# Kernel tuning notes

Hardware: AMD Instinct MI355X
Metric: run time of the kernel (lower is better)

Reference implementation:

```python
"""Hybrid autoregressive decoder layer with parallel head groups (Hymba-style integration).

Each layer is two adaLN-modulated, post-normalised (DeepNorm) residual sub-layers:
  1) token mixing: one combined input projection whose columns are partitioned among
     head group A = DeepSeek sparse attention (lightning indexer, causal top-k key selection,
        gathered multi-query attention with T5 relative-position bias), and
     head group B = multi-head latent attention (low-rank q and kv, decoupled rotary key);
     group outputs are concatenated over heads and mapped by one output projection;
  2) channel mixing: gated MLP with a causal depthwise width-3 convolution on the gate
     branch between the up-projection and the SiLU.
  x <- LayerNorm(alpha * x + (1 + gate(c)) * sublayer(x * (1 + scale(c)) + shift(c)))
Inputs: x (B,S,D) f32, c (B,D) f32, positions (B,S) int32, per-layer weights stacked on a
leading DEPTH axis, rel_bias (32, A_HEADS) shared by all layers.
Output: (B,S,D).
"""
import math
import jax
import jax.numpy as jnp
from jax import lax
import numpy as np

D_MODEL = 4096
BATCH = 4
SEQ = 2048
DEPTH = 1

A_HEAD_DIM = 128
A_HEADS = D_MODEL // (2 * A_HEAD_DIM)
IDX_HEADS = 32
IDX_HEAD_DIM = 128
IDX_ROPE_DIM = 64
TOPK_MAX = 256
V_HEAD_DIM = 128
B_HEADS = D_MODEL // (2 * V_HEAD_DIM)
Q_LORA_RANK = 1024
KV_LORA_RANK = 512
QK_NOPE_DIM = 128
QK_ROPE_DIM = 64
D_FF = 11008
CONV_WIDTH = 3
REL_BUCKETS = 32
REL_MAX_DIST = 128
ROPE_THETA = 10000.0
Q_BLOCK = 128
LN_EPS = 1e-5
RMS_EPS = 1e-6
NEG_INF = -1e30
DEEPNORM_ALPHA = (2 * DEPTH) ** 0.25
DEEPNORM_BETA = (8 * DEPTH) ** -0.25
MIX_WIDTH = A_HEADS * A_HEAD_DIM + B_HEADS * V_HEAD_DIM
IN_SPLITS = (A_HEADS * A_HEAD_DIM, A_HEAD_DIM, A_HEAD_DIM,
             IDX_HEADS * IDX_HEAD_DIM, IDX_HEAD_DIM, IDX_HEADS,
             Q_LORA_RANK, KV_LORA_RANK, QK_ROPE_DIM)
IN_WIDTH = sum(IN_SPLITS)
SPLIT_POINTS = [int(v) for v in np.cumsum(IN_SPLITS)[:-1]]


def layer_norm(x, g, b):
    xf = x.astype(jnp.float32)
    mu = jnp.mean(xf, axis=-1, keepdims=True)
    var = jnp.mean(jnp.square(xf - mu), axis=-1, keepdims=True)
    y = (xf - mu) * lax.rsqrt(var + LN_EPS)
    return (y * g.astype(jnp.float32) + b.astype(jnp.float32)).astype(x.dtype)


def rms_norm(x, g):
    xf = x.astype(jnp.float32)
    y = xf * lax.rsqrt(jnp.mean(jnp.square(xf), axis=-1, keepdims=True) + RMS_EPS)
    return (y * g.astype(jnp.float32)).astype(x.dtype)


def rope(x, pos):
    half = x.shape[-1] // 2
    freqs = ROPE_THETA ** (-jnp.arange(half, dtype=jnp.float32) / half)
    ang = pos.astype(jnp.float32)[:, :, None] * freqs
    cos = jnp.cos(ang)[:, :, None, :].astype(x.dtype)
    sin = jnp.sin(ang)[:, :, None, :].astype(x.dtype)
    x1, x2 = x[..., :half], x[..., half:]
    return jnp.concatenate([x1 * cos - x2 * sin, x1 * sin + x2 * cos], axis=-1)


def rel_bucket(rel):
    n = jnp.maximum(rel, 0)
    max_exact = REL_BUCKETS // 2
    nf = jnp.maximum(n, 1).astype(jnp.float32)
    large = max_exact + (jnp.log(nf / max_exact) / math.log(REL_MAX_DIST / max_exact)
                         * (REL_BUCKETS - max_exact)).astype(jnp.int32)
    large = jnp.minimum(large, REL_BUCKETS - 1)
    return jnp.where(n < max_exact, n, large)


def dsa_attention(q, k, v, iq, ik, iw, pos, rel_bias):
    B_, S = q.shape[0], q.shape[1]
    topk = min(TOPK_MAX, S // 4)
    nope = IDX_HEAD_DIM - IDX_ROPE_DIM
    iq = jnp.concatenate([iq[..., :nope], rope(iq[..., nope:], pos)], axis=-1)
    ik_h = ik[:, :, None, :]
    ik = jnp.concatenate([ik_h[..., :nope], rope(ik_h[..., nope:], pos)], axis=-1)[:, :, 0, :]
    iw = iw * (IDX_HEADS ** -0.5)
    idx_scale = IDX_HEAD_DIM ** -0.5
    att_scale = A_HEAD_DIM ** -0.5
    key_idx = jnp.arange(S)
    gather = jax.vmap(lambda arr, ii: arr[ii])

    def block(i):
        t0 = i * Q_BLOCK
        qb = lax.dynamic_slice_in_dim(q, t0, Q_BLOCK, axis=1)
        iqb = lax.dynamic_slice_in_dim(iq, t0, Q_BLOCK, axis=1)
        iwb = lax.dynamic_slice_in_dim(iw, t0, Q_BLOCK, axis=1)
        posb = lax.dynamic_slice_in_dim(pos, t0, Q_BLOCK, axis=1)
        tq = t0 + jnp.arange(Q_BLOCK)
        causal = key_idx[None, :] <= tq[:, None]
        dots = jnp.einsum('bthd,bsd->bths', iqb, ik, preferred_element_type=jnp.float32) * idx_scale
        score = jnp.einsum('bths,bth->bts', jax.nn.relu(dots), iwb.astype(jnp.float32))
        score = jnp.where(causal[None], score, NEG_INF)
        _, sel = lax.top_k(score, topk)
        valid = sel <= tq[None, :, None]
        k_sel = gather(k, sel)
        v_sel = gather(v, sel)
        pos_sel = gather(pos, sel)
        bias = rel_bias[rel_bucket(posb[:, :, None] - pos_sel)]
        logits = jnp.einsum('bthd,btkd->bhtk', qb, k_sel, preferred_element_type=jnp.float32) * att_scale
        logits = logits + jnp.transpose(bias, (0, 3, 1, 2)).astype(jnp.float32)
        logits = jnp.where(valid[:, None], logits, NEG_INF)
        p = jax.nn.softmax(logits, axis=-1).astype(v.dtype)
        return jnp.einsum('bhtk,btkd->bthd', p, v_sel)

    out = lax.map(block, jnp.arange(S // Q_BLOCK))
    return jnp.moveaxis(out, 0, 1).reshape(B_, S, A_HEADS * A_HEAD_DIM)


def mla_attention(q_lat, kv_lat, k_rope, pos, q_norm_g, w_uq, kv_norm_g, w_ukv):
    B_, S = q_lat.shape[0], q_lat.shape[1]
    q = (rms_norm(q_lat, q_norm_g) @ w_uq).reshape(B_, S, B_HEADS, QK_NOPE_DIM + QK_ROPE_DIM)
    q = jnp.concatenate([q[..., :QK_NOPE_DIM], rope(q[..., QK_NOPE_DIM:], pos)], axis=-1)
    kv = (rms_norm(kv_lat, kv_norm_g) @ w_ukv).reshape(B_, S, B_HEADS, QK_NOPE_DIM + V_HEAD_DIM)
    k_r = jnp.broadcast_to(rope(k_rope[:, :, None, :], pos), (B_, S, B_HEADS, QK_ROPE_DIM))
    k = jnp.concatenate([kv[..., :QK_NOPE_DIM], k_r], axis=-1)
    v = kv[..., QK_NOPE_DIM:]
    scale = (QK_NOPE_DIM + QK_ROPE_DIM) ** -0.5
    key_idx = jnp.arange(S)

    def block(i):
        t0 = i * Q_BLOCK
        qb = lax.dynamic_slice_in_dim(q, t0, Q_BLOCK, axis=1)
        tq = t0 + jnp.arange(Q_BLOCK)
        logits = jnp.einsum('bthd,bshd->bhts', qb, k, preferred_element_type=jnp.float32) * scale
        logits = jnp.where((key_idx[None, :] <= tq[:, None])[None, None], logits, NEG_INF)
        p = jax.nn.softmax(logits, axis=-1).astype(v.dtype)
        return jnp.einsum('bhts,bshd->bthd', p, v)

    out = lax.map(block, jnp.arange(S // Q_BLOCK))
    return jnp.moveaxis(out, 0, 1).reshape(B_, S, B_HEADS * V_HEAD_DIM)


def causal_dwconv(h, w, b):
    S = h.shape[1]
    hp = jnp.pad(h, ((0, 0), (CONV_WIDTH - 1, 0), (0, 0)))
    out = b
    for j in range(CONV_WIDTH):
        out = out + w[j] * hp[:, j:j + S]
    return out


def conv_glu_ffn(u, w_gate, w_up, conv_w, conv_b, w_down):
    g = causal_dwconv(u @ w_gate, conv_w, conv_b)
    return (jax.nn.silu(g) * (u @ w_up)) @ w_down


def setup_inputs(seed: int = 0) -> dict:
    key = jax.random.key(seed)
    ks = jax.random.split(key, 24)
    f32 = jnp.float32
    L = DEPTH

    def nrm(k, shape, scale):
        return jax.random.normal(k, shape, f32) * scale

    x = nrm(ks[0], (BATCH, SEQ, D_MODEL), 1.0)
    c = nrm(ks[1], (BATCH, D_MODEL), 1.0)
    positions = (jax.random.randint(ks[2], (BATCH, 1), 0, 1024, dtype=jnp.int32)
                 + jnp.arange(SEQ, dtype=jnp.int32)[None, :])
    w_ada = nrm(ks[3], (L, D_MODEL, 6 * D_MODEL), 0.1 * D_MODEL ** -0.5)
    b_ada = nrm(ks[4], (L, 6 * D_MODEL), 0.01)
    col_scale = np.ones((IN_WIDTH,), np.float32)
    v_off = IN_SPLITS[0] + IN_SPLITS[1]
    col_scale[v_off:v_off + A_HEAD_DIM] = DEEPNORM_BETA
    w_in = nrm(ks[5], (L, D_MODEL, IN_WIDTH), D_MODEL ** -0.5) * jnp.asarray(col_scale)
    rel_bias = nrm(ks[6], (REL_BUCKETS, A_HEADS), 0.5)
    q_norm_g = 1.0 + nrm(ks[7], (L, Q_LORA_RANK), 0.02)
    w_uq = nrm(ks[8], (L, Q_LORA_RANK, B_HEADS * (QK_NOPE_DIM + QK_ROPE_DIM)), Q_LORA_RANK ** -0.5)
    kv_norm_g = 1.0 + nrm(ks[9], (L, KV_LORA_RANK), 0.02)
    w_uk = nrm(ks[10], (L, KV_LORA_RANK, B_HEADS, QK_NOPE_DIM), KV_LORA_RANK ** -0.5)
    w_uv = nrm(ks[11], (L, KV_LORA_RANK, B_HEADS, V_HEAD_DIM), DEEPNORM_BETA * KV_LORA_RANK ** -0.5)
    w_ukv = jnp.concatenate([w_uk, w_uv], axis=-1).reshape(L, KV_LORA_RANK, B_HEADS * (QK_NOPE_DIM + V_HEAD_DIM))
    w_o = nrm(ks[12], (L, MIX_WIDTH, D_MODEL), DEEPNORM_BETA * MIX_WIDTH ** -0.5)
    ln1_g = 1.0 + nrm(ks[13], (L, D_MODEL), 0.02)
    ln1_b = nrm(ks[14], (L, D_MODEL), 0.02)
    w_gate = nrm(ks[15], (L, D_MODEL, D_FF), D_MODEL ** -0.5)
    w_up = nrm(ks[16], (L, D_MODEL, D_FF), DEEPNORM_BETA * D_MODEL ** -0.5)
    conv_w = nrm(ks[17], (L, CONV_WIDTH, D_FF), CONV_WIDTH ** -0.5)
    conv_b = nrm(ks[18], (L, D_FF), 0.02)
    w_down = nrm(ks[19], (L, D_FF, D_MODEL), DEEPNORM_BETA * D_FF ** -0.5)
    ln2_g = 1.0 + nrm(ks[20], (L, D_MODEL), 0.02)
    ln2_b = nrm(ks[21], (L, D_MODEL), 0.02)
    return {'x': x, 'c': c, 'positions': positions, 'w_ada': w_ada, 'b_ada': b_ada,
            'w_in': w_in, 'rel_bias': rel_bias, 'q_norm_g': q_norm_g, 'w_uq': w_uq,
            'kv_norm_g': kv_norm_g, 'w_ukv': w_ukv, 'w_o': w_o, 'ln1_g': ln1_g, 'ln1_b': ln1_b,
            'w_gate': w_gate, 'w_up': w_up, 'conv_w': conv_w, 'conv_b': conv_b,
            'w_down': w_down, 'ln2_g': ln2_g, 'ln2_b': ln2_b}


def reference(x, c, positions, w_ada, b_ada, w_in, rel_bias, q_norm_g, w_uq, kv_norm_g, w_ukv,
              w_o, ln1_g, ln1_b, w_gate, w_up, conv_w, conv_b, w_down, ln2_g, ln2_b):
    B_, S = x.shape[0], x.shape[1]
    c_act = jax.nn.silu(c)
    for l in range(DEPTH):
        mod = (c_act @ w_ada[l] + b_ada[l])[:, None, :]
        sh_a, sc_a, g_a, sh_f, sc_f, g_f = jnp.split(mod, 6, axis=-1)
        u = x * (1 + sc_a) + sh_a
        a_q, a_k, a_v, i_q, i_k, i_w, b_ql, b_kvl, b_kr = jnp.split(u @ w_in[l], SPLIT_POINTS, axis=-1)
        y_a = dsa_attention(a_q.reshape(B_, S, A_HEADS, A_HEAD_DIM), a_k, a_v,
                            i_q.reshape(B_, S, IDX_HEADS, IDX_HEAD_DIM), i_k, i_w,
                            positions, rel_bias)
        y_b = mla_attention(b_ql, b_kvl, b_kr, positions, q_norm_g[l], w_uq[l], kv_norm_g[l], w_ukv[l])
        mix = jnp.concatenate([y_a, y_b], axis=-1) @ w_o[l]
        x = layer_norm(DEEPNORM_ALPHA * x + (1 + g_a) * mix, ln1_g[l], ln1_b[l])
        u = x * (1 + sc_f) + sh_f
        y = conv_glu_ffn(u, w_gate[l], w_up[l], conv_w[l], conv_b[l], w_down[l])
        x = layer_norm(DEEPNORM_ALPHA * x + (1 + g_f) * y, ln2_g[l], ln2_b[l])
    return x
```

## Files before the change

### kernel.hip

```cpp
#include <hip/hip_runtime.h>
#include <cstdio>
#include <cstdint>

namespace pg8 {
#define PG8_LAS __attribute__((address_space(3)))
typedef unsigned short bf16_t;
typedef short bf16x8 __attribute__((ext_vector_type(8)));
typedef float f32x4 __attribute__((ext_vector_type(4)));
typedef unsigned u32x4 __attribute__((ext_vector_type(4)));
constexpr int BM = 256, BK = 64, HALF = 128, HTB = HALF * BK * 2  , STAGE_BYTES = 8 * HTB, NXCD = 8, WGM = 8;

__host__ __device__ __forceinline__ int lds_byte(int r, int c) { const int st = (r >> 4) * 2 + (c >> 5), rr = r & 15, cc = c & 31, ob = rr * 64 + cc * 2; return st * 1024 + (ob ^ (((ob >> 9) & 1) << 5)); }
__host__ __device__ __forceinline__ void stage_rc(int b, int& R, int& C) { const int st = b / 1024, sb = b % 1024, swz = sb ^ (((sb >> 9) & 1) << 5); R = (st >> 1) * 16 + swz / 64; C = (st & 1) * 32 + (swz % 64) / 2; }
__host__ __device__ __forceinline__ int perm32(int rho) { const int n = rho >> 4, i = rho & 15; return 8 * (i >> 2) + 4 * n + (i & 3); }

struct Unit { int pm, pn; };
struct Gemm { const bf16_t* A; const bf16_t* Bt; int lda, K; };
typedef int i32x4 __attribute__((ext_vector_type(4)));
typedef int i32x8 __attribute__((ext_vector_type(8)));
__device__ __forceinline__ i32x8 cat8(bf16x8 lo, bf16x8 hi) { return __builtin_shufflevector(__builtin_bit_cast(i32x4, lo), __builtin_bit_cast(i32x4, hi), 0, 1, 2, 3, 4, 5, 6, 7); }

struct StaticOrder {
    int nM, nN, nwg, G, c;
    __host__ __device__ void init(int M, int N, int G_, int c_) { nM = M / BM; nN = N / BM; nwg = nM * nN; G = G_; c = c_; }
    __host__ __device__ bool next(int i, Unit& u) const {
        const long L = (long)i * G + c; if (L >= nwg) return false;
        int wgid = (int)L; { const int q = nwg / NXCD, r = nwg % NXCD, xcd = wgid % NXCD, off = wgid / NXCD; wgid = (xcd < r ? xcd * (q + 1) : r * (q + 1) + (xcd - r) * q) + off; }
        const int nig = WGM * nN, gid = wgid / nig, fm = gid * WGM, gsz = (nM - fm) < WGM ? (nM - fm) : WGM;
        u.pm = fm + ((wgid % nig) % gsz); u.pn = (wgid % nig) / gsz; return true;
    }
    __device__ __forceinline__ void a_ready(const Unit&) const {}
    __device__ __forceinline__ void done(const Unit&) const {}
};

__device__ __forceinline__ unsigned cvt_pk_bf16(float lo, float hi) { unsigned r; asm volatile("v_cvt_pk_bf16_f32 %0, %1, %2" : "=v"(r) : "v"(lo), "v"(hi)); return r; }
__device__ __forceinline__ u32x4 pack8(const f32x4 v0, const f32x4 v1) { u32x4 w; w.x = cvt_pk_bf16(v0[0], v0[1]); w.y = cvt_pk_bf16(v0[2], v0[3]); w.z = cvt_pk_bf16(v1[0], v1[1]); w.w = cvt_pk_bf16(v1[2], v1[3]); return w; }
__device__ __forceinline__ void rope8(f32x4& v0, f32x4& v1, const float* rp) {
    const f32x4 c0 = *(const f32x4*)rp, c1 = *(const f32x4*)(rp + 4);
    float a, b;
    a = v0[0] * c0[0] - v0[1] * c0[1]; b = v0[0] * c0[1] + v0[1] * c0[0]; v0[0] = a; v0[1] = b;
    a = v0[2] * c0[2] - v0[3] * c0[3]; b = v0[2] * c0[3] + v0[3] * c0[2]; v0[2] = a; v0[3] = b;
    a = v1[0] * c1[0] - v1[1] * c1[1]; b = v1[0] * c1[1] + v1[1] * c1[0]; v1[0] = a; v1[1] = b;
    a = v1[2] * c1[2] - v1[3] * c1[3]; b = v1[2] * c1[3] + v1[3] * c1[2]; v1[2] = a; v1[3] = b;
}

struct EpiPlain {
    static constexpr bool PERM = true, AFTER_DRAIN = false;
    bf16_t* O; int ldc;
    __device__ __forceinline__ void operator()(const f32x4 (&acc)[2][2][4][2], const Unit& u, int wr, int wc, int fr, int fq) const {
        const int row0 = u.pm * BM + wr * 64 + fr, col0 = u.pn * BM + wc * 32 + 8 * fq;
#pragma unroll
        for (int ai = 0; ai < 2; ++ai)
#pragma unroll
            for (int m = 0; m < 4; ++m) { bf16_t* rowp = O + (size_t)(row0 + ai * HALF + m * 16) * ldc + col0;
#pragma unroll
                for (int bj = 0; bj < 2; ++bj) *(u32x4*)(rowp + bj * HALF) = pack8(acc[ai][bj][m][0], acc[ai][bj][m][1]); }
    }
};

struct EpiProj {
    static constexpr bool PERM = true, AFTER_DRAIN = false;
    bf16_t *AQ, *AKV, *IQ, *IKX, *QL, *KVL; float *IW, *RSQQ, *RSQK; const float* ROPE; bf16_t* KR2;
    __device__ __forceinline__ void operator()(const f32x4 (&acc)[2][2][4][2], const Unit& u, int wr, int wc, int fr, int fq) const {
        const int pn = u.pn; bf16_t* dst; int pitch, coff, kind = 0; unsigned ropemask = 0u;
        if (pn < 8) { dst = AQ; pitch = 2048; coff = pn * 256; }
        else if (pn == 8) { dst = AKV; pitch = 256; coff = 0; }
        else if (pn < 25) { dst = IQ; pitch = 4096; coff = (pn - 9) * 256; ropemask = 0xAu; }
        else if (pn == 25) { dst = IKX; pitch = 256; coff = 0; ropemask = 0x6u; kind = 3; }
        else if (pn < 30) { dst = QL; pitch = 1024; coff = (pn - 26) * 256; kind = 1; }
        else { dst = KVL; pitch = 512; coff = (pn - 30) * 256; kind = 2; }
        const int row0 = u.pm * BM + wr * 64 + fr, lc0 = wc * 32 + 8 * fq, i0 = 16 * (wc & 1) + 4 * fq;
#pragma unroll
        for (int ai = 0; ai < 2; ++ai)
#pragma unroll
            for (int m = 0; m < 4; ++m) {
                const int row = row0 + ai * HALF + m * 16; float ss = 0.f;
#pragma unroll
                for (int bj = 0; bj < 2; ++bj) {
                    f32x4 v0 = acc[ai][bj][m][0], v1 = acc[ai][bj][m][1];
                    if (pn < 8) { v0 = v0 * (0.08838834764831845f * 1.4426950408889634f); v1 = v1 * (0.08838834764831845f * 1.4426950408889634f); }
                    if ((ropemask >> (2 * bj + (wc >> 1))) & 1u) rope8(v0, v1, ROPE + ((size_t)row * 32 + i0) * 2);
                    if (kind == 1 || kind == 2) ss += (v0[0] * v0[0] + v0[1] * v0[1]) + (v0[2] * v0[2] + v0[3] * v0[3]) + (v1[0] * v1[0] + v1[1] * v1[1]) + (v1[2] * v1[2] + v1[3] * v1[3]);
                    if (kind == 3 && bj == 1 && wc == 2) { float* iw = IW + (size_t)row * 32 + 8 * fq; *(f32x4*)iw = v0; *(f32x4*)(iw + 4) = v1; }
                    if (kind == 3 && bj == 1 && wc < 2) *(u32x4*)(KR2 + (size_t)row * 2048 + lc0) = pack8(v0, v1);
                    if (kind == 1 || kind == 2) {
                        int w0 = 0, w1 = 0; w0 = __builtin_amdgcn_cvt_pk_fp8_f32(v0[0], v0[1], w0, false); w0 = __builtin_amdgcn_cvt_pk_fp8_f32(v0[2], v0[3], w0, true);
                        w1 = __builtin_amdgcn_cvt_pk_fp8_f32(v1[0], v1[1], w1, false); w1 = __builtin_amdgcn_cvt_pk_fp8_f32(v1[2], v1[3], w1, true);
                        typedef unsigned u32x2 __attribute__((ext_vector_type(2)));
                        *(u32x2*)((unsigned char*)dst + (size_t)row * pitch + coff + lc0 + bj * HALF) = (u32x2){(unsigned)w0, (unsigned)w1}; }
                    else *(u32x4*)(dst + (size_t)row * pitch + coff + lc0 + bj * HALF) = pack8(v0, v1);
                }
                if (kind == 1 || kind == 2) {
                    ss += __shfl_xor(ss, 16); ss += __shfl_xor(ss, 32);
                    if (fq == 0) { if (kind == 1) RSQQ[(size_t)row * 16 + (pn - 26) * 4 + wc] = ss; else RSQK[(size_t)row * 8 + (pn - 30) * 4 + wc] = ss; }
                }
            }
    }
};

template <bool ISQ> struct EpiUp {
    static constexpr bool PERM = true, AFTER_DRAIN = false;
    bf16_t* O; int ldc; const float* RSQ; const float* ROPE;
    __device__ __forceinline__ void operator()(const f32x4 (&acc)[2][2][4][2], const Unit& u, int wr, int wc, int fr, int fq) const {
        const int row0 = u.pm * BM + wr * 64 + fr, col0 = u.pn * BM + wc * 32 + 8 * fq, i0 = 16 * (wc & 1) + 4 * fq;
#pragma unroll
        for (int ai = 0; ai < 2; ++ai)
#pragma unroll
            for (int m = 0; m < 4; ++m) {
                const int row = row0 + ai * HALF + m * 16; float rs;
                if (ISQ) { const f32x4* p = (const f32x4*)(RSQ + (size_t)row * 16); const f32x4 a = p[0], b = p[1], c = p[2], d = p[3];
                    const float s = ((a[0] + a[1]) + (a[2] + a[3])) + ((b[0] + b[1]) + (b[2] + b[3])) + ((c[0] + c[1]) + (c[2] + c[3])) + ((d[0] + d[1]) + (d[2] + d[3]));
                    rs = (0.07216878364870322f * 1.4426950408889634f / 32.0f) / sqrtf(s * (1.0f / 1024.0f) + 1e-6f); }
                else { const f32x4* p = (const f32x4*)(RSQ + (size_t)row * 8); const f32x4 a = p[0], b = p[1];
                    const float s = ((a[0] + a[1]) + (a[2] + a[3])) + ((b[0] + b[1]) + (b[2] + b[3]));
                    rs = (1.0f / 16.0f) / sqrtf(s * (1.0f / 512.0f) + 1e-6f); }
#pragma unroll
                for (int bj = 0; bj < 2; ++bj) {
                    f32x4 v0 = acc[ai][bj][m][0] * rs, v1 = acc[ai][bj][m][1] * rs;
                    if (ISQ) { if ((4 * u.pn + 2 * bj + (wc >> 1)) % 3 == 2) rope8(v0, v1, ROPE + ((size_t)row * 32 + i0) * 2); }
                    *(u32x4*)(O + (size_t)row * ldc + col0 + bj * HALF) = pack8(v0, v1);
                }
            }
    }
};

struct EpiVT {
    static constexpr bool PERM = true, AFTER_DRAIN = false;
    bf16_t* O; const float* RSQ;
    __device__ __forceinline__ void operator()(const f32x4 (&acc)[2][2][4][2], const Unit& u, int wr, int wc, int fr, int fq) const {
        const int row0 = u.pm * BM + wr * 64 + fr, col0 = u.pn * BM + wc * 32 + 8 * fq;
        f32x4 rs[2][2];
#pragma unroll
        for (int bj = 0; bj < 2; ++bj)
#pragma unroll
            for (int e = 0; e < 8; ++e) { const f32x4* p = (const f32x4*)(RSQ + (size_t)(col0 + bj * HALF + e) * 8); const f32x4 a = p[0], b = p[1];
                const float s = ((a[0] + a[1]) + (a[2] + a[3])) + ((b[0] + b[1]) + (b[2] + b[3]));
                rs[bj][e >> 2][e & 3] = (1.0f / 16.0f) / sqrtf(s * (1.0f / 512.0f) + 1e-6f); }
#pragma unroll
        for (int ai = 0; ai < 2; ++ai)
#pragma unroll
            for (int m = 0; m < 4; ++m) { bf16_t* rowp = O + (size_t)(row0 + ai * HALF + m * 16) * 8192 + col0;
#pragma unroll
                for (int bj = 0; bj < 2; ++bj) *(u32x4*)(rowp + bj * HALF) = pack8(acc[ai][bj][m][0] * rs[bj][0], acc[ai][bj][m][1] * rs[bj][1]); }
    }
};

struct EpiZ {
    static constexpr bool PERM = false, AFTER_DRAIN = false;
    const float* R; float* Z; const float* gate; float alpha, ascale;
    __device__ __forceinline__ void operator()(const f32x4 (&acc)[2][2][4][2], const Unit& u, int wr, int wc, int fr, int fq) const {
        const int row0 = u.pm * BM + wr * 64 + fr, col0 = u.pn * BM + wc * 32 + 4 * fq;
        const float* gp = gate + (size_t)((u.pm * BM) >> 11) * 24576 + col0;
        f32x4 gv[2][2];
#pragma unroll
        for (int bj = 0; bj < 2; ++bj)
#pragma unroll
            for (int n = 0; n < 2; ++n) gv[bj][n] = (*(const f32x4*)(gp + bj * HALF + 16 * n) + 1.0f) * ascale;
#pragma unroll
        for (int ai = 0; ai < 2; ++ai)
#pragma unroll
            for (int m = 0; m < 4; ++m) { const size_t ro = (size_t)(row0 + ai * HALF + m * 16) * 4096 + col0;
#pragma unroll
                for (int bj = 0; bj < 2; ++bj)
#pragma unroll
                    for (int n = 0; n < 2; ++n) { const f32x4 r = *(const f32x4*)(R + ro + bj * HALF + 16 * n);
                        *(f32x4*)(Z + ro + bj * HALF + 16 * n) = r * alpha + gv[bj][n] * acc[ai][bj][m][n]; } }
    }
};

template <class Epi, class Sched, bool ALIGN_EPI = false, bool SP2 = false, bool FP8 = false>
__device__ __forceinline__ void gemm_phase(PG8_LAS unsigned char* lds, const Gemm g, const Sched& S, const Epi& E) {
    const int tid = threadIdx.x, wid = __builtin_amdgcn_readfirstlane(tid >> 6), lane = tid & 63, wr = wid >> 2, wc = wid & 3, fr = lane & 15, fq = lane >> 4;
    const int K = g.K, nt = K / BK, lda = g.lda;
    unsigned voffA[2], voffB[2];
#pragma unroll
    for (int i = 0; i < 2; ++i) { int R, C; stage_rc(tid * 16 + i * 8192, R, C); const int Rb = Epi::PERM ? ((R & ~31) + perm32(R & 31)) : R;
        voffA[i] = (unsigned)(R * lda + C) * 2u; voffB[i] = (unsigned)(Rb * K + C) * 2u; }
    const size_t kstep = (size_t)(BK * 2);
    const size_t hstep = (size_t)HALF * K * 2, hstepA = (size_t)HALF * lda * 2;
    const size_t tstep = 2 * hstep, tstepA = 2 * hstepA;
    const unsigned ldsw = (unsigned)wid * 1024u;
    const int aoff = lds_byte(wr * 64 + fr, fq * 8), boff = lds_byte(wc * 32 + fr, fq * 8);
#define PG8_SA(b, h) (((b) * 2 + (h)) * HTB)
#define PG8_SB(b, h) ((4 + (b) * 2 + (h)) * HTB)
#define PG8_STAGE(bufoff, gbase, voff) do { _Pragma("unroll") for (int _i = 0; _i < 2; ++_i) \
        __builtin_amdgcn_global_load_lds((const unsigned*)((const char*)(gbase) + (voff)[_i]), (PG8_LAS unsigned*)(lds + (bufoff) + ldsw + _i * 8192), 16, 0, 0); } while (0)
#define PG8_LDA(dst, b, h) do { if constexpr (FP8) { _Pragma("unroll") for (int m = 0; m < 4; ++m) dst##8[m] = __builtin_shufflevector(*(const PG8_LAS i32x4*)(lds + PG8_SA(b, h) + aoff + m * 2048), *(const PG8_LAS i32x4*)(lds + PG8_SA(b, h) + aoff + m * 2048 + 1024), 0, 1, 2, 3, 4, 5, 6, 7); } \
        else { _Pragma("unroll") for (int m = 0; m < 4; ++m) _Pragma("unroll") for (int k = 0; k < 2; ++k) dst[m][k] = *(const PG8_LAS bf16x8*)(lds + PG8_SA(b, h) + aoff + m * 2048 + k * 1024); } } while (0)
#define PG8_LDB(dst, b, h) do { if constexpr (FP8) { _Pragma("unroll") for (int n = 0; n < 2; ++n) dst##8[n] = __builtin_shufflevector(*(const PG8_LAS i32x4*)(lds + PG8_SB(b, h) + boff + n * 2048), *(const PG8_LAS i32x4*)(lds + PG8_SB(b, h) + boff + n * 2048 + 1024), 0, 1, 2, 3, 4, 5, 6, 7); } \
        else { _Pragma("unroll") for (int n = 0; n < 2; ++n) _Pragma("unroll") for (int k = 0; k < 2; ++k) dst[n][k] = *(const PG8_LAS bf16x8*)(lds + PG8_SB(b, h) + boff + n * 2048 + k * 1024); } } while (0)
#define PG8_MMA(ai, bj, At, Bt) do { __builtin_amdgcn_s_setprio(1); \
        if constexpr (FP8) { _Pragma("unroll") for (int m = 0; m < 4; ++m) _Pragma("unroll") for (int n = 0; n < 2; ++n) \
            asm volatile("v_mfma_f32_16x16x128_f8f6f4 %0, %1, %2, %0" : "+v"(acc[ai][bj][m][n]) : "v"(Bt##8[n]), "v"(At##8[m])); } \
        else { _Pragma("unroll") for (int m = 0; m < 4; ++m) _Pragma("unroll") for (int n = 0; n < 2; ++n) _Pragma("unroll") for (int k = 0; k < 2; ++k) \
            acc[ai][bj][m][n] = __builtin_amdgcn_mfma_f32_16x16x32_bf16(Bt[n][k], At[m][k], acc[ai][bj][m][n], 0, 0, 0); } \
        __builtin_amdgcn_s_setprio(0); } while (0)
#define PG8_WAIT_V(n) asm volatile("s_waitcnt vmcnt(" #n ")" ::: "memory")
#define PG8_WAIT_L(n) asm volatile("s_waitcnt lgkmcnt(" #n ")" ::: "memory")
#define PG8_BAR __builtin_amdgcn_s_barrier()
#define PG8_SCHED __builtin_amdgcn_sched_barrier(0)
    Unit cur, nxt; int ui = 0;
    if (!S.next(0, cur)) return;
    f32x4 acc[2][2][4][2];
#pragma unroll
    for (int a = 0; a < 2; ++a)
#pragma unroll
        for (int b = 0; b < 2; ++b)
#pragma unroll
            for (int m = 0; m < 4; ++m)
#pragma unroll
                for (int n = 0; n < 2; ++n) acc[a][b][m][n] = (f32x4){0.f, 0.f, 0.f, 0.f};
    bf16x8 At[4][2], B0[2][2], B1[2][2]; i32x8 At8[4], B08[2], B18[2];
    const char* cA = (const char*)g.A + (size_t)cur.pm * tstepA; const char* cB = (const char*)g.Bt + (size_t)cur.pn * tstep;
    S.a_ready(cur);
    if constexpr (SP2) {
        PG8_STAGE(PG8_SB(0, 0), cB, voffB); PG8_STAGE(PG8_SB(0, 1), cB + hstep, voffB); PG8_STAGE(PG8_SA(0, 0), cA, voffA); PG8_STAGE(PG8_SA(0, 1), cA + hstepA, voffA);
        if (wr == 1) PG8_BAR;
        PG8_WAIT_V(2); PG8_BAR;
        PG8_STAGE(PG8_SB(1, 0), cB + kstep, voffB); PG8_STAGE(PG8_SA(1, 0), cA + kstep, voffA); PG8_STAGE(PG8_SB(1, 1), cB + hstep + kstep, voffB);
        PG8_WAIT_V(6); PG8_BAR;
    } else {
        PG8_STAGE(PG8_SB(0, 0), cB, voffB); PG8_STAGE(PG8_SA(0, 0), cA, voffA); PG8_STAGE(PG8_SB(0, 1), cB + hstep, voffB); PG8_STAGE(PG8_SA(0, 1), cA + hstepA, voffA);
        if (wr == 1) PG8_BAR;
        PG8_WAIT_V(4); PG8_BAR;
        PG8_STAGE(PG8_SB(1, 0), cB + kstep, voffB); PG8_STAGE(PG8_SA(1, 0), cA + kstep, voffA); PG8_STAGE(PG8_SB(1, 1), cB + hstep + kstep, voffB);
        PG8_WAIT_V(6); PG8_BAR;
    }
    for (;;) {
        const bool has_next = S.next(ui + 1, nxt);
        const char* nA = has_next ? (const char*)g.A + (size_t)nxt.pm * tstepA : cA; const char* nB = has_next ? (const char*)g.Bt + (size_t)nxt.pn * tstep : cB;
        for (int t = 0; t < nt; t += 2) {
            const bool last = (t == nt - 2);
            const char* a1 = cA + (size_t)(t + 1) * kstep;
            const char* a2 = last ? nA : cA + (size_t)(t + 2) * kstep; const char* b2 = last ? nB : cB + (size_t)(t + 2) * kstep;
            const char* a3 = a2 + kstep; const char* b3 = b2 + kstep;
            if (last && has_next) S.a_ready(nxt);
            if constexpr (SP2) {
            PG8_LDB(B0, 0, 0); PG8_LDB(B1, 0, 1); PG8_SCHED; PG8_LDA(At, 0, 0); PG8_STAGE(PG8_SA(1, 1), a1 + hstepA, voffA);
            PG8_WAIT_V(8); PG8_WAIT_L(0); PG8_BAR; PG8_MMA(0, 0, At, B0); PG8_MMA(0, 1, At, B1); PG8_BAR; PG8_SCHED;
            PG8_LDA(At, 0, 1); PG8_STAGE(PG8_SB(0, 0), b2, voffB); PG8_STAGE(PG8_SB(0, 1), b2 + hstep, voffB); PG8_STAGE(PG8_SA(0, 0), a2, voffA);
            PG8_WAIT_V(8); PG8_WAIT_L(0); PG8_BAR; PG8_MMA(1, 0, At, B0); PG8_MMA(1, 1, At, B1); PG8_BAR; PG8_SCHED;
            PG8_LDB(B0, 1, 0); PG8_LDB(B1, 1, 1); PG8_SCHED; PG8_LDA(At, 1, 0); PG8_STAGE(PG8_SA(0, 1), a2 + hstepA, voffA);
            PG8_WAIT_V(8); PG8_WAIT_L(0); PG8_BAR; PG8_MMA(0, 0, At, B0); PG8_MMA(0, 1, At, B1); PG8_BAR; PG8_SCHED;
            PG8_LDA(At, 1, 1); PG8_STAGE(PG8_SB(1, 0), b3, voffB); PG8_STAGE(PG8_SB(1, 1), b3 + hstep, voffB); PG8_STAGE(PG8_SA(1, 0), a3, voffA);
            PG8_WAIT_V(8); PG8_WAIT_L(0); PG8_BAR; PG8_MMA(1, 0, At, B0); PG8_MMA(1, 1, At, B1); PG8_BAR; PG8_SCHED;
            } else {
            PG8_LDB(B0, 0, 0); PG8_SCHED; PG8_LDA(At, 0, 0); PG8_STAGE(PG8_SA(1, 1), a1 + hstepA, voffA);
            PG8_WAIT_L(8); PG8_BAR; PG8_WAIT_L(0); PG8_MMA(0, 0, At, B0); PG8_BAR; PG8_SCHED;
            PG8_LDB(B1, 0, 1); PG8_STAGE(PG8_SB(0, 0), b2, voffB);
            PG8_BAR; PG8_WAIT_L(0); PG8_MMA(0, 1, At, B1); PG8_BAR;
            PG8_LDA(At, 0, 1); PG8_STAGE(PG8_SA(0, 0), a2, voffA);
            PG8_BAR; PG8_WAIT_L(0); PG8_MMA(1, 0, At, B0); PG8_BAR; PG8_SCHED;
            PG8_STAGE(PG8_SB(0, 1), b2 + hstep, voffB);
            PG8_WAIT_V(6); PG8_BAR; PG8_MMA(1, 1, At, B1); PG8_BAR;
            PG8_LDB(B0, 1, 0); PG8_SCHED; PG8_LDA(At, 1, 0); PG8_STAGE(PG8_SA(0, 1), a2 + hstepA, voffA);
            PG8_WAIT_L(8); PG8_BAR; PG8_WAIT_L(0); PG8_MMA(0, 0, At, B0); PG8_BAR; PG8_SCHED;
            PG8_LDB(B1, 1, 1); PG8_STAGE(PG8_SB(1, 0), b3, voffB);
            PG8_BAR; PG8_WAIT_L(0); PG8_MMA(0, 1, At, B1); PG8_BAR;
            PG8_LDA(At, 1, 1); PG8_STAGE(PG8_SA(1, 0), a3, voffA);
            PG8_BAR; PG8_WAIT_L(0); PG8_MMA(1, 0, At, B0); PG8_BAR; PG8_SCHED;
            PG8_STAGE(PG8_SB(1, 1), b3 + hstep, voffB);
            PG8_WAIT_V(6); PG8_BAR; PG8_MMA(1, 1, At, B1); PG8_BAR;
            }
        }
        if constexpr (ALIGN_EPI) { if (wr == 0) PG8_BAR; }
        if constexpr (!Epi::AFTER_DRAIN) { E(acc, cur, wr, wc, fr, fq); S.done(cur); }
        if (!has_next) break;
#pragma unroll
        for (int a = 0; a < 2; ++a)
#pragma unroll
            for (int b = 0; b < 2; ++b)
#pragma unroll
                for (int m = 0; m < 4; ++m)
#pragma unroll
                    for (int n = 0; n < 2; ++n) acc[a][b][m][n] = (f32x4){0.f, 0.f, 0.f, 0.f};
        cur = nxt; cA = nA; cB = nB; ++ui;
        if constexpr (ALIGN_EPI) { if (wr == 1) PG8_BAR; }
    }
    PG8_WAIT_V(0);
    if constexpr (!ALIGN_EPI) { if (wr == 0) PG8_BAR; }
    PG8_BAR;
    if constexpr (Epi::AFTER_DRAIN) { E.fused(acc, cur, wr, wc, fr, fq, lds, wid, lane); S.done(cur); }
#undef PG8_SA
#undef PG8_SB
#undef PG8_STAGE
#undef PG8_LDA
#undef PG8_LDB
#undef PG8_MMA
#undef PG8_WAIT_V
#undef PG8_WAIT_L
#undef PG8_BAR
#undef PG8_SCHED
}
}
constexpr int NWAVES = 8;
constexpr int BATCH = 4, SEQ = 2048, D = 4096, M = BATCH * SEQ, FF = 11008, NIN = 8192  , NGU = 2 * FF;
constexpr int N_PHASES = 11;
#ifndef DSA_NAIVE
#define DSA_NAIVE 0
#endif
#ifndef MK_ONE_LAUNCH
#define MK_ONE_LAUNCH 1
#endif
constexpr float LN_EPS = 1e-5f, ALPHA = 1.189207115002721f;

constexpr size_t MiB = 1u << 20;
constexpr size_t WS_CTL = 0, CTL_ZERO_BYTES = 1 * MiB;
constexpr size_t WS_MOD = 1 * MiB, WS_ROPE = 2 * MiB, WS_RSQQ = 4 * MiB, WS_RSQK = 4 * MiB + 512 * 1024, WS_IW = 5 * MiB, WS_VTA = 6 * MiB;
constexpr size_t WS_WIN = 8 * MiB, WS_WUQ = 72 * MiB, WS_WUKV = 78 * MiB, WS_WO = 82 * MiB, WS_WGU = 114 * MiB, WS_WD = 286 * MiB;
constexpr size_t WS_U = 372 * MiB, WS_AQ = 436 * MiB, WS_AKV = 468 * MiB, WS_IQ = 472 * MiB, WS_IKX = 536 * MiB, WS_QL = 540 * MiB, WS_KVL = 556 * MiB;
constexpr size_t WS_QB = 564 * MiB, WS_KV = 612 * MiB, WS_KN = 612 * MiB, WS_VT = 644 * MiB, WS_SC = 676 * MiB, WS_MIX = 740 * MiB, WS_Z1 = 804 * MiB, WS_X1 = 932 * MiB;
constexpr size_t WS_GU = 436 * MiB  , WS_H = 1060 * MiB, WS_KR2 = 1232 * MiB  , WS_END = 1264 * MiB;
static_assert(WS_GU + (size_t)M * NGU * 2 <= WS_X1, "GU overlay");
constexpr int CW_TMO = 0, CW_CODE = 1, CW_BAR = 4096;

constexpr int RING_OFF = 0, RING_BYTES = 131072;
constexpr int LDSCTL_OFF = 157696, MISC_OFF = LDSCTL_OFF + 320;
constexpr int LDS_BYTES = 160768;

#define GAS __attribute__((address_space(1)))
#define LAS __attribute__((address_space(3)))
typedef unsigned short bf16;
typedef unsigned v4u __attribute__((ext_vector_type(4)));
typedef unsigned v2u __attribute__((ext_vector_type(2)));
typedef float f32x4 __attribute__((ext_vector_type(4)));
typedef float f32x2 __attribute__((ext_vector_type(2)));
typedef GAS unsigned gu32;
#define RLX_AGENT __ATOMIC_RELAXED, __HIP_MEMORY_SCOPE_AGENT
#define LDS_WAIT() asm volatile("s_waitcnt lgkmcnt(0)" ::: "memory")
#define VM_WAIT() asm volatile("s_waitcnt vmcnt(0)" ::: "memory")
__device__ __forceinline__ unsigned f2bf(float f) { unsigned u = __builtin_bit_cast(unsigned, f); return (u + 0x7fffu + ((u >> 16) & 1u)) >> 16; }
__device__ __forceinline__ unsigned pk2(float lo, float hi) { return f2bf(lo) | (f2bf(hi) << 16); }
__device__ __forceinline__ float bflo(unsigned w) { return __builtin_bit_cast(float, w << 16); }
__device__ __forceinline__ float bfhi(unsigned w) { return __builtin_bit_cast(float, w & 0xffff0000u); }

#define XB_TMO      128
#define XB_XCNT(j)  (256  + 64 * (j))
#define XB_XSUB(j)  (1280 + 64 * (j))
#define XB_XGEN(j)  (2304 + 64 * (j))
#define XB_TOP      3328
#define XB_TOPGEN   3392
#define XCD_BAR_WORDS 3456
#define XB_SPIN_CAP (1u << 18)
__device__ __forceinline__ unsigned xb_ld(unsigned* p)              { return __hip_atomic_load(p, __ATOMIC_RELAXED, __HIP_MEMORY_SCOPE_AGENT); }
__device__ __forceinline__ unsigned xb_add(unsigned* p, unsigned v) { return __hip_atomic_fetch_add(p, v, __ATOMIC_RELAXED, __HIP_MEMORY_SCOPE_AGENT); }
__device__ __forceinline__ unsigned xb_xcc_id() { return (unsigned)__builtin_amdgcn_s_getreg((3 << 11) | 20) & 0xFu; }
#define XB_SPIN(cond, bar) do { unsigned _sp = 0; while (cond) { __builtin_amdgcn_s_sleep(1); \
    if ((++_sp & 255u) == 0u) { if (xb_ld(&(bar)[XB_TMO])) break; if (_sp > XB_SPIN_CAP) { atomicAdd(&(bar)[XB_TMO], 1u); break; } } } } while (0)
struct XcdBarrier { unsigned* bar; unsigned x; volatile LAS unsigned* st; };
__device__ __forceinline__ XcdBarrier xcd_barrier_post(unsigned* bar, volatile LAS unsigned* st) {
    XcdBarrier b; b.bar = bar; b.x = xb_xcc_id(); b.st = st;
    if (threadIdx.x == 0) (void)xb_add(&bar[XB_XCNT(b.x)], 1u);
    return b;
}
__device__ __forceinline__ void xcd_barrier_complete(unsigned* bar, unsigned x, unsigned& nloc, unsigned& nx) {
    const unsigned G = gridDim.x * gridDim.y * gridDim.z;
    unsigned sum, cnt, mine, sp = 0u;
    for (;;) {
        sum = 0u; cnt = 0u; mine = 0u;
#pragma unroll
        for (unsigned j = 0; j < 16; ++j) { const unsigned c = xb_ld(&bar[XB_XCNT(j)]); sum += c; cnt += (c > 0u) ? 1u : 0u; mine = (j == x) ? c : mine; }
        if (sum == G) break;
        __builtin_amdgcn_s_sleep(1);
        if ((++sp & 255u) == 0u) { if (xb_ld(&bar[XB_TMO])) break; if (sp > XB_SPIN_CAP) { atomicAdd(&bar[XB_TMO], 1u); break; } }
    }
    nloc = mine > 0u ? mine : 1u; nx = cnt > 0u ? cnt : 1u;
}
__device__ __forceinline__ void xcd_barrier(const XcdBarrier& b) {
    asm volatile("s_waitcnt vmcnt(0)" ::: "memory");
    __syncthreads();
    if (threadIdx.x == 0) {
        unsigned* bar = b.bar;
        __builtin_amdgcn_s_waitcnt(0);
        unsigned nloc = b.st[0], nx = b.st[1];
        if (nloc == 0u) { xcd_barrier_complete(bar, b.x, nloc, nx); b.st[0] = nloc; b.st[1] = nx; }
        const unsigned old = xb_add(&bar[XB_XSUB(b.x)], 1u);
        const unsigned gen = old / nloc;
        if (old + 1u == (gen + 1u) * nloc) {
            __builtin_amdgcn_fence(__ATOMIC_RELEASE, "agent");
            asm volatile("s_waitcnt vmcnt(0)" ::: "memory");
            const unsigned og = xb_add(&bar[XB_TOP], 1u);
            const unsigned tg = og / nx;
            if (og + 1u == (tg + 1u) * nx) xb_add(&bar[XB_TOPGEN], 1u);
            else XB_SPIN(xb_ld(&bar[XB_TOPGEN]) == tg, bar);
            __builtin_amdgcn_fence(__ATOMIC_ACQUIRE, "agent");
            xb_add(&bar[XB_XGEN(b.x)], 1u);
            asm volatile("s_waitcnt vmcnt(0)" ::: "memory");
        } else {
            XB_SPIN(xb_ld(&bar[XB_XGEN(b.x)]) == gen, bar);
            __builtin_amdgcn_fence(__ATOMIC_ACQUIRE, "agent");
            asm volatile("s_waitcnt vmcnt(0)" ::: "memory");
        }
    }
    __syncthreads();
}

struct Frame {
    LAS unsigned char* lds;
    volatile LAS unsigned* MISC;
    gu32* ctl;
    int tid, lane, wave;
    int vcu, G;
    unsigned char* ws;
    const float* in[21];
    float* out;
};
__device__ __forceinline__ float wave_sum(float v) {
#pragma unroll
    for (int o = 1; o < 64; o <<= 1) v += __shfl_xor(v, o);
    return v;
}
__device__ __forceinline__ float wave_max(float v) {
#pragma unroll
    for (int o = 1; o < 64; o <<= 1) v = fmaxf(v, __shfl_xor(v, o));
    return v;
}
__device__ __forceinline__ int wave_isum(int v) {
#pragma unroll
    for (int o = 1; o < 64; o <<= 1) v += __shfl_xor(v, o);
    return v;
}
enum { I_X = 0, I_C, I_POS, I_WADA, I_BADA, I_WIN, I_RELB, I_QG, I_WUQ, I_KVG, I_WUKV, I_WO, I_LN1G, I_LN1B, I_WG, I_WU, I_CW, I_CB, I_WD, I_LN2G, I_LN2B };

__device__ const unsigned char BUCKET_TAB[128] = {0, 1, 2, 3, 4, 5, 6, 7, 8, 9, 10, 11, 12, 13, 14, 15, 16, 16, 16, 17, 17, 18, 18, 18, 19, 19, 19, 20, 20, 20, 20, 21, 21, 21, 21, 22, 22, 22, 22, 22, 23, 23, 23, 23, 23, 23, 24, 24, 24, 24, 24, 24, 25, 25, 25, 25, 25, 25, 25, 26, 26, 26, 26, 26, 26, 26, 26, 27, 27, 27, 27, 27, 27, 27, 27, 27, 27, 28, 28, 28, 28, 28, 28, 28, 28, 28, 28, 29, 29, 29, 29, 29, 29, 29, 29, 29, 29, 29, 29, 30, 30, 30, 30, 30, 30, 30, 30, 30, 30, 30, 30, 30, 30, 31, 31, 31, 31, 31, 31, 31, 31, 31, 31, 31, 31, 31, 31, 31};
__device__ const double ROPE_FREV[32] = {
    0.15915494309189535, 0.11934937021124886, 0.08949940160889101, 0.06711508300522726,
    0.050329212104487035, 0.03774158471741977, 0.0283021958306234, 0.02122365276477766,
    0.015915494309189534, 0.011934937021124886, 0.008949940160889102, 0.006711508300522725,
    0.005032921210448704, 0.003774158471741977, 0.00283021958306234, 0.0021223652764777662,
    0.0015915494309189536, 0.0011934937021124885, 0.0008949940160889102, 0.0006711508300522726,
    0.0005032921210448703, 0.00037741584717419774, 0.00028302195830623395, 0.0002122365276477766,
    0.00015915494309189535, 0.00011934937021124886, 8.949940160889102e-05, 6.711508300522725e-05,
    5.0329212104487035e-05, 3.774158471741978e-05, 2.8302195830623396e-05, 2.122365276477766e-05
};

__device__ __forceinline__ int colmap(int kind, int c) {
    if (kind == 0) return c;
    if (kind == 1) {
        if (c < 2304) return c;
        if (c < 6528) { const int base = (c < 6400) ? 2304 : 6400; const int r = c - base, h = r >> 7, d = r & 127;
            if (d < 64) return c; const int j = d - 64; return base + h * 128 + 64 + 2 * (j & 31) + (j >> 5); }
        if (c < 6560) return 6592 + (c - 6528);
        if (c < 7584) return 6656 + (c - 6560);
        if (c < 8096) return 7680 + (c - 7584);
        const int j = c - 8096; return 6528 + 2 * (j & 31) + (j >> 5);
    }
    if (kind == 2) { const int h = c / 192, d = c - h * 192; if (d < 128) return c; const int j = d - 128; return h * 192 + 128 + 2 * (j & 31) + (j >> 5); }
    if (kind == 3) return (c >> 7) * 256 + (c & 127);
    if (kind == 5) return (c >> 8) * 128 + (c & 127) + ((c & 128) ? 2048 : 0);
    return (c >> 7) * 256 + 128 + (c & 127);
}
constexpr int TT_IN = 32 * 64, TT_UQ = 8 * 24, TT_UKV = 4 * 32, TT_O = 32 * 32, TT_G = 32 * 86, TT_D = 86 * 32;
constexpr int TT_TOTAL = TT_IN + TT_UQ + TT_UKV + TT_O + 2 * TT_G + TT_D;
struct TJob { const float* W; const float* scale; bf16* WT; int K, N, kind, k0, n0; float f8s; };
__device__ __forceinline__ TJob tjob(const Frame& F, int t) {
    TJob j; j.scale = nullptr; j.f8s = 0.f; int nnt;
    if (t < TT_IN) { j.W = F.in[I_WIN]; j.WT = (bf16*)(F.ws + WS_WIN); j.K = 4096; j.N = 8160; j.kind = 1; nnt = 64; }
    else if ((t -= TT_IN) < TT_UQ) { j.W = F.in[I_WUQ]; j.scale = F.in[I_QG]; j.WT = (bf16*)(F.ws + WS_WUQ); j.K = 1024; j.N = 3072; j.kind = 2; j.f8s = 32.0f; nnt = 24; }
    else if ((t -= TT_UQ) < TT_UKV) { j.W = F.in[I_WUKV]; j.scale = F.in[I_KVG]; j.WT = (bf16*)(F.ws + WS_WUKV); j.K = 512; j.N = 4096; j.kind = 5; j.f8s = 16.0f; nnt = 32; }
    else if ((t -= TT_UKV) < TT_O) { j.W = F.in[I_WO]; j.WT = (bf16*)(F.ws + WS_WO); j.K = 4096; j.N = 4096; j.kind = 0; j.f8s = 128.0f; nnt = 32; }
    else if ((t -= TT_O) < TT_G) { j.W = F.in[I_WG]; j.WT = (bf16*)(F.ws + WS_WGU); j.K = 4096; j.N = FF; j.kind = 3; nnt = 86; }
    else if ((t -= TT_G) < TT_G) { j.W = F.in[I_WU]; j.WT = (bf16*)(F.ws + WS_WGU); j.K = 4096; j.N = FF; j.kind = 4; nnt = 86; }
    else { t -= TT_G; j.W = F.in[I_WD]; j.WT = (bf16*)(F.ws + WS_WD); j.K = FF; j.N = 4096; j.kind = 0; nnt = 32; }
    j.k0 = (t / nnt) * 128; j.n0 = (t % nnt) * 128; return j;
}
__device__ __forceinline__ void tr_load(const Frame& F, int t, f32x4 (&ld)[8]) {
    const TJob j = tjob(F, t); const int rsub = F.lane >> 5, c4 = F.lane & 31, n = j.n0 + 4 * c4;
#pragma unroll
    for (int i = 0; i < 8; ++i) { const int k = j.k0 + 16 * F.wave + 2 * i + rsub;
        f32x4 v = (f32x4){0.f, 0.f, 0.f, 0.f};
        if (n < j.N) v = __builtin_nontemporal_load((const f32x4*)(j.W + (size_t)k * j.N + n));
        if (j.scale) v = v * j.scale[k];
        ld[i] = v; }
}
__device__ __forceinline__ void p0_prologue(Frame& F) {
    const int g = blockIdx.x, G = F.G;
    { float* ROPE = (float*)(F.ws + WS_ROPE); const int* pos = (const int*)F.in[I_POS];
      for (int idx = g * 512 + F.tid; idx < M * 32; idx += G * 512) { const int m = idx >> 5, i = idx & 31;
          const double r = (double)pos[m] * ROPE_FREV[i]; const float fr = (float)(r - __builtin_floor(r)) * 2.0f;
          ROPE[2 * idx] = cospif(fr); ROPE[2 * idx + 1] = sinpif(fr); } }
    { v4u* z = (v4u*)((bf16*)(F.ws + WS_WIN) + (size_t)6624 * 4096);
      for (int idx = g * 512 + F.tid; idx < 32 * 4096 / 8; idx += G * 512) z[idx] = (v4u){0u, 0u, 0u, 0u}; }
    {
        LAS float* CACT = (LAS float*)F.lds; LAS float* RED = (LAS float*)(F.lds + 65536);
        for (int idx = F.tid; idx < 4 * 4096; idx += 512) { const float c = F.in[I_C][idx]; CACT[idx] = c / (1.0f + __expf(-c)); }
        __syncthreads();
        for (int it = g; it < 256; it += G) {
            const int ln = F.lane < 48 ? F.lane : 47; const float* wp = F.in[I_WADA] + (size_t)(512 * F.wave) * 24576 + it * 96 + 2 * ln;
            f32x2 acc[4];
#pragma unroll
            for (int b = 0; b < 4; ++b) acc[b] = (f32x2){0.f, 0.f};
            for (int k = 0; k < 512; k += 16) {
                f32x2 wv[16];
#pragma unroll
                for (int i = 0; i < 16; ++i) wv[i] = __builtin_nontemporal_load((const f32x2*)(wp + (size_t)(k + i) * 24576));
#pragma unroll
                for (int i = 0; i < 16; ++i)
#pragma unroll
                    for (int b = 0; b < 4; ++b) acc[b] += wv[i] * CACT[b * 4096 + 512 * F.wave + k + i];
            }
            if (F.lane < 48) {
#pragma unroll
                for (int b = 0; b < 4; ++b) *(LAS f32x2*)(RED + (F.wave * 4 + b) * 96 + 2 * F.lane) = acc[b]; }
            __syncthreads();
            if (F.tid < 384) { const int b = F.tid / 96, c = F.tid % 96; float s = F.in[I_BADA][it * 96 + c];
#pragma unroll
              for (int w = 0; w < 8; ++w) s += RED[(w * 4 + b) * 96 + c];
              ((float*)(F.ws + WS_MOD))[b * 24576 + it * 96 + c] = s; }
            __syncthreads();
        }
    }
    {
        const int tb = (int)((long)TT_TOTAL * g / G), te = (int)((long)TT_TOTAL * (g + 1) / G);
        LAS float* T = (LAS float*)F.lds;
        f32x4 ldA[8], ldB[8];
        if (tb < te) tr_load(F, tb, ldA);
        if (tb + 1 < te) tr_load(F, tb + 1, ldB);
#define TR_STEP(LD, t_) do { \
            { const int rsub = F.lane >> 5, c4 = F.lane & 31; \
              _Pragma("unroll") for (int i = 0; i < 8; ++i) { const int k = 16 * F.wave + 2 * i + rsub; *(LAS f32x4*)(T + 132 * k + ((4 * c4) ^ (4 * ((k >> 3) & 15)))) = LD[i]; } } \
            __syncthreads(); \
            const TJob j = tjob(F, (t_)); \
            if ((t_) + 2 < te) tr_load(F, (t_) + 2, LD); \
            { const int c = F.lane & 15; \
              _Pragma("unroll") for (int q = 0; q < 4; ++q) { const int n = (F.lane >> 4) + 4 * F.wave + 32 * q; const LAS float* s = T + 132 * (8 * c) + (n ^ (4 * c)); \
                  if (j.f8s != 0.f) { const float fs = j.f8s; int w0 = 0, w1 = 0; \
                      w0 = __builtin_amdgcn_cvt_pk_fp8_f32(s[0] * fs, s[132] * fs, w0, false); w0 = __builtin_amdgcn_cvt_pk_fp8_f32(s[2 * 132] * fs, s[3 * 132] * fs, w0, true); \
                      w1 = __builtin_amdgcn_cvt_pk_fp8_f32(s[4 * 132] * fs, s[5 * 132] * fs, w1, false); w1 = __builtin_amdgcn_cvt_pk_fp8_f32(s[6 * 132] * fs, s[7 * 132] * fs, w1, true); \
                      if (j.n0 + n < j.N) *(v2u*)((unsigned char*)j.WT + (size_t)colmap(j.kind, j.n0 + n) * j.K + j.k0 + 8 * c) = (v2u){(unsigned)w0, (unsigned)w1}; } \
                  else { v4u o; o.x = pk2(s[0], s[132]); o.y = pk2(s[2 * 132], s[3 * 132]); o.z = pk2(s[4 * 132], s[5 * 132]); o.w = pk2(s[6 * 132], s[7 * 132]); \
                  if (j.n0 + n < j.N) *(v4u*)(j.WT + (size_t)colmap(j.kind, j.n0 + n) * j.K + j.k0 + 8 * c) = o; } } } \
            __syncthreads(); } while (0)
        for (int t = tb; t < te; t += 2) { TR_STEP(ldA, t); if (t + 1 < te) TR_STEP(ldB, t + 1); }
#undef TR_STEP
    }
}

__device__ __forceinline__ void p1_modulate(Frame& F) {
    const int gw = F.vcu * NWAVES + F.wave, NGW = F.G * NWAVES; const float* mod = (const float*)(F.ws + WS_MOD); bf16* U = (bf16*)(F.ws + WS_U);
    for (int m = gw; m < M; m += NGW) { const float* mb = mod + (size_t)(m >> 11) * 24576; const f32x4* xr = (const f32x4*)(F.in[I_X] + (size_t)m * D) + F.lane;
#pragma unroll 4
        for (int j = 0; j < 16; ++j) { const f32x4 v = xr[64 * j], sh = *((const f32x4*)mb + F.lane + 64 * j), sc = *((const f32x4*)(mb + 4096) + F.lane + 64 * j);
            const f32x4 o = v * (sc + 1.0f) + sh; v2u w; w.x = pk2(o[0], o[1]); w.y = pk2(o[2], o[3]);
            *((v2u*)(U + (size_t)m * D) + F.lane + 64 * j) = w; } }
}
__device__ __forceinline__ void ln_stats(const f32x4 (&v)[16], float& mean, float& rstd) {
    float s = 0.f;
#pragma unroll
    for (int j = 0; j < 16; ++j) s += (v[j][0] + v[j][1]) + (v[j][2] + v[j][3]);
    mean = wave_sum(s) * (1.0f / D); float q = 0.f;
#pragma unroll
    for (int j = 0; j < 16; ++j) { const f32x4 d = v[j] - mean; q += (d[0] * d[0] + d[1] * d[1]) + (d[2] * d[2] + d[3] * d[3]); }
    rstd = 1.0f / sqrtf(wave_sum(q) * (1.0f / D) + LN_EPS);
}
__device__ __forceinline__ void p6_ln1(Frame& F) {
    const int gw = F.vcu * NWAVES + F.wave, NGW = F.G * NWAVES; const float* mod = (const float*)(F.ws + WS_MOD); bf16* U = (bf16*)(F.ws + WS_U);
    const float* Z1 = (const float*)(F.ws + WS_Z1); float* X1 = (float*)(F.ws + WS_X1);
    for (int m = gw; m < M; m += NGW) { const float* mb = mod + (size_t)(m >> 11) * 24576; const f32x4* zr = (const f32x4*)(Z1 + (size_t)m * D) + F.lane;
        f32x4 v[16];
#pragma unroll
        for (int j = 0; j < 16; ++j) v[j] = zr[64 * j];
        float mean, rstd; ln_stats(v, mean, rstd);
#pragma unroll
        for (int j = 0; j < 16; ++j) { const f32x4 gg = *((const f32x4*)F.in[I_LN1G] + F.lane + 64 * j), bb = *((const f32x4*)F.in[I_LN1B] + F.lane + 64 * j);
            const f32x4 x1 = (v[j] - mean) * rstd * gg + bb;
            *((f32x4*)(X1 + (size_t)m * D) + F.lane + 64 * j) = x1;
            const f32x4 sh = *((const f32x4*)(mb + 3 * 4096) + F.lane + 64 * j), sc = *((const f32x4*)(mb + 4 * 4096) + F.lane + 64 * j);
            const f32x4 o = x1 * (sc + 1.0f) + sh; v2u w; w.x = pk2(o[0], o[1]); w.y = pk2(o[2], o[3]);
            *((v2u*)(U + (size_t)m * D) + F.lane + 64 * j) = w; } }
}
__device__ __forceinline__ void p10_ln2(Frame& F) {
    const int gw = F.vcu * NWAVES + F.wave, NGW = F.G * NWAVES;
    for (int m = gw; m < M; m += NGW) { f32x4* zr = (f32x4*)(F.out + (size_t)m * D) + F.lane;
        f32x4 v[16];
#pragma unroll
        for (int j = 0; j < 16; ++j) v[j] = zr[64 * j];
        float mean, rstd; ln_stats(v, mean, rstd);
#pragma unroll
        for (int j = 0; j < 16; ++j) { const f32x4 gg = *((const f32x4*)F.in[I_LN2G] + F.lane + 64 * j), bb = *((const f32x4*)F.in[I_LN2B] + F.lane + 64 * j);
            zr[64 * j] = (v[j] - mean) * rstd * gg + bb; } }
}
__device__ __forceinline__ void p8_hpass(Frame& F) {
    const bf16* GU = (const bf16*)(F.ws + WS_GU); bf16* H = (bf16*)(F.ws + WS_H);
    const float* cw = F.in[I_CW]; const float* cb = F.in[I_CB];
    const size_t total = (size_t)M * (FF / 8);
    for (size_t idx = (size_t)blockIdx.x * 512 + F.tid; idx < total; idx += (size_t)F.G * 512) {
        const int m = (int)(idx / (FF / 8)), c = (int)(idx % (FF / 8)) * 8, t = m & (SEQ - 1);
        const size_t gcol = (size_t)(c >> 7) * 256 + (c & 127);
        const v4u g2 = *(const v4u*)(GU + (size_t)m * NGU + gcol), up = *(const v4u*)(GU + (size_t)m * NGU + gcol + 128);
        v4u g1 = (v4u){0u, 0u, 0u, 0u}, g0 = (v4u){0u, 0u, 0u, 0u};
        if (t >= 1) g1 = *(const v4u*)(GU + (size_t)(m - 1) * NGU + gcol);
        if (t >= 2) g0 = *(const v4u*)(GU + (size_t)(m - 2) * NGU + gcol);
        float o[8];
#pragma unroll
        for (int e = 0; e < 8; ++e) { const unsigned w2 = g2[e >> 1], w1 = g1[e >> 1], w0 = g0[e >> 1], wu = up[e >> 1];
            const float a2 = (e & 1) ? bfhi(w2) : bflo(w2), a1 = (e & 1) ? bfhi(w1) : bflo(w1), a0 = (e & 1) ? bfhi(w0) : bflo(w0), uu = (e & 1) ? bfhi(wu) : bflo(wu);
            const float gg = cb[c + e] + cw[c + e] * a0 + cw[FF + c + e] * a1 + cw[2 * FF + c + e] * a2;
            o[e] = gg / (1.0f + __expf(-gg)) * uu; }
        v4u w; w.x = pk2(o[0], o[1]); w.y = pk2(o[2], o[3]); w.z = pk2(o[4], o[5]); w.w = pk2(o[6], o[7]);
        *(v4u*)(H + (size_t)m * FF + c) = w;
    }
}


namespace att {
typedef float f32x16 __attribute__((ext_vector_type(16)));
typedef short bf16x8 __attribute__((ext_vector_type(8)));
constexpr int VP = 144;
constexpr int KREG = 32768, VREG = 24576, V_OFF = 2 * KREG;
constexpr int X_OFF = V_OFF + 3 * VREG;
__device__ __forceinline__ int swap23(int r) { return (r & ~12) | ((r & 4) << 1) | ((r & 8) >> 1); }
__device__ __forceinline__ unsigned sortable(float f) { const unsigned u = __builtin_bit_cast(unsigned, f); return (u & 0x80000000u) ? ~u : (u | 0x80000000u); }

template <int OFF> __device__ __forceinline__ void lds_rd128(bf16x8& d, unsigned addr) { asm volatile("ds_read_b128 %0, %1 offset:%2" : "=v"(d) : "v"(addr), "n"(OFF)); }
template <int N> __device__ __forceinline__ void lgkm_wait(bf16x8& d) { asm volatile("s_waitcnt lgkmcnt(%1)" : "+v"(d) : "n"(N)); }
struct Stg {
    const unsigned char* base;
    unsigned koff[4], voff[3];
    unsigned ldsk, ldsv;
    int nk, nv;
    template <int E> __device__ __forceinline__ void k() { if (E < nk) __builtin_amdgcn_global_load_lds((const unsigned*)(base + koff[E]), (LAS unsigned*)(unsigned long long)(ldsk + E * 1024), 16, 0, 0); }
    template <int E> __device__ __forceinline__ void v() { if (E < nv) __builtin_amdgcn_global_load_lds((const unsigned*)(base + voff[E]), (LAS unsigned*)(unsigned long long)(ldsv + E * 1024), 16, 0, 0); }
};
template <int N, int KSTEPS, int KP, int PF, bool DMA> struct SStep {
    static __device__ __forceinline__ void run(bf16x8 (&fr)[PF], f32x16 (&sa)[2], const bf16x8 (&qf)[KSTEPS], unsigned base, Stg& st) {
        constexpr int NMM = 2 * KSTEPS, kb = N / KSTEPS, s = N % KSTEPS, GAP = NMM / 4;
        lgkm_wait<((NMM - N < PF) ? NMM - N : PF) - 1>(fr[N % PF]);
        sa[kb] = __builtin_amdgcn_mfma_f32_32x32x16_bf16(fr[N % PF], qf[s], sa[kb], 0, 0, 0);
        if constexpr (N + PF < NMM) lds_rd128<32 * ((N + PF) / KSTEPS) * KP + 32 * ((N + PF) % KSTEPS)>(fr[N % PF], base);
        if constexpr (DMA && N % 2 == 1 && N < 8) st.template k<N / 2>();
        if constexpr (DMA && N % 2 == 1 && N >= 8 && N < 14) st.template v<(N - 8) / 2>();
        if constexpr (N + 1 < NMM) SStep<N + 1, KSTEPS, KP, PF, DMA>::run(fr, sa, qf, base, st);
    }
};
template <int N, int PF> struct PVStep {
    static __device__ __forceinline__ void run(bf16x8 (&fr)[PF], f32x16 (&o)[4], const bf16x8 (&pf)[4], unsigned base) {
        constexpr int d = N / 4, ks = N % 4;
        lgkm_wait<((16 - N < PF) ? 16 - N : PF) - 1>(fr[N % PF]);
        o[d] = __builtin_amdgcn_mfma_f32_32x32x16_bf16(fr[N % PF], pf[ks], o[d], 0, 0, 0);
        if constexpr (N + PF < 16) lds_rd128<32 * ((N + PF) / 4) * VP + 32 * ((N + PF) % 4)>(fr[N % PF], base);
        if constexpr (N + 1 < 16) PVStep<N + 1, PF>::run(fr, o, pf, base);
    }
};
template <int N, int KSTEPS, int KP, int PF> struct SPre { static __device__ __forceinline__ void run(bf16x8 (&fr)[PF], unsigned base) {
    lds_rd128<32 * (N / KSTEPS) * KP + 32 * (N % KSTEPS)>(fr[N], base); if constexpr (N + 1 < PF) SPre<N + 1, KSTEPS, KP, PF>::run(fr, base); } };
template <int N, int PF> struct PVPre { static __device__ __forceinline__ void run(bf16x8 (&fr)[PF], unsigned base) {
    lds_rd128<32 * (N / 4) * VP + 32 * (N % 4)>(fr[N], base); if constexpr (N + 1 < PF) PVPre<N + 1, PF>::run(fr, base); } };
__device__ __forceinline__ void dsa_topk(Frame& F, int b, int q0, int slot) {
    const int tid = F.tid, lane = F.lane, w = F.wave; LAS unsigned char* lds = F.lds; const size_t brow = (size_t)b * SEQ;
    LAS unsigned* bmp = (LAS unsigned*)(lds + X_OFF) + slot * 1024;
    LAS float* rb2 = (LAS float*)(lds + X_OFF + 8192 + 1024);
    {
        const float* SC = (const float*)(F.ws + WS_SC);
        for (int idx = tid; idx < 2048; idx += 512) rb2[idx] = F.in[I_RELB][(int)BUCKET_TAB[idx >> 4] * 16 + (idx & 15)] * 1.4426950408889634f;
        for (int tt = 0; tt < 2; ++tt) {
            const int t = q0 + 2 * w + tt, n = t + 1; const float* row = SC + (brow + t) * SEQ;
            unsigned u[32];
#pragma unroll
            for (int j = 0; j < 32; ++j) { const int s = 64 * j + lane; u[j] = 0u; if (64 * j < n) { if (s < n) u[j] = sortable(row[s]); } }
            unsigned T = 1u;
            bool exact = true;
            if (n > 256) {
                T = 0u; exact = false;
                for (int bit = 31; bit >= 0; --bit) {
                    const unsigned cand = T | (1u << bit); int c = 0;
#pragma unroll
                    for (int j = 0; j < 32; ++j) c += __popcll(__ballot(u[j] >= cand));
                    if (c >= 256) T = cand;
                    if (c == 256) { exact = true; break; }
                }
            }
            if (exact) {
#pragma unroll
                for (int j = 0; j < 32; ++j) { const unsigned long long mk = __ballot(u[j] >= T); if (lane < 2) bmp[(2 * w + tt) * 64 + 2 * j + lane] = (unsigned)(mk >> (32 * lane)); }
            } else {
                int need = 256;
#pragma unroll
                for (int j = 0; j < 32; ++j) need -= __popcll(__ballot(u[j] > T));
#pragma unroll
                for (int j = 0; j < 32; ++j) { unsigned long long mk = __ballot(u[j] > T), eq = __ballot(u[j] == T);
                    while (eq != 0ull && need > 0) { const unsigned long long low = eq & (~eq + 1ull); mk |= low; eq ^= low; --need; }
                    if (lane < 2) bmp[(2 * w + tt) * 64 + 2 * j + lane] = (unsigned)(mk >> (32 * lane)); }
            }
        }
    }
}
template <int MODE> __device__ __forceinline__ void attn_unit(Frame& F, int b, int h, int q0, int slot) {
    constexpr int KD = MODE == 0 ? 192 : 128, KCH = KD / 8, KP = (KCH + 1) * 16, KSTEPS = KD / 16, KTILE = 64 * KP;
    constexpr int KROWCH = KCH + 1;
    static_assert(64 * KP <= KREG && 128 * VP <= VREG, "tile buffers");
    const int tid = F.tid, lane = F.lane, w = F.wave, l32 = lane & 31, hh = lane >> 5;
    LAS unsigned char* lds = F.lds;
    unsigned long long wsl_ = (unsigned long long)F.ws; asm volatile("" : "+s"(wsl_));
    unsigned char* const WSP = (unsigned char*)wsl_;
    unsigned long long posl_ = (unsigned long long)F.in[I_POS]; asm volatile("" : "+s"(posl_)); const int* const POSP = (const int*)posl_;
    const bf16* QG; const bf16* KG; const bf16* K2G = nullptr; const bf16* VTG; bf16* MIX = (bf16*)(WSP + WS_MIX);
    if (MODE == 0) { QG = (const bf16*)(WSP + WS_QB); KG = (const bf16*)(WSP + WS_KN); K2G = (const bf16*)(WSP + WS_IKX); VTG = (const bf16*)(WSP + WS_VT) + (size_t)(h * 128) * M; }
    else { QG = (const bf16*)(WSP + WS_AQ); KG = (const bf16*)(WSP + WS_AKV); VTG = (const bf16*)(WSP + WS_VTA); }
    const size_t brow = (size_t)b * SEQ;
    int tq, qhead;
    if (MODE == 0) { tq = q0 + 32 * w + l32; qhead = h; } else { tq = q0 + 2 * w + (l32 >> 4); qhead = l32 & 15; }
    const int nt = MODE == 0 ? (q0 + 256) / 64 : (q0 + 16 + 63) / 64;
    LAS unsigned* bmp = (LAS unsigned*)(lds + X_OFF) + slot * 1024;
    LAS int* posk = (LAS int*)(lds + X_OFF + 8192);
    LAS int* farf = (LAS int*)(lds + X_OFF + 8192 + 512);
    LAS float* rb2 = (LAS float*)(lds + X_OFF + 8192 + 1024);
    bf16x8 qf[KSTEPS];
    int posq = 0, minposq = 0; float bias_far = 0.f;
    if (MODE == 1) { const int* pos = POSP; posq = pos[brow + tq]; const int p0 = pos[brow + q0 + 2 * w], p1 = pos[brow + q0 + 2 * w + 1]; minposq = p0 < p1 ? p0 : p1; }
    Stg st; st.base = WSP;
    { constexpr int NKI = (64 * KROWCH + 63) / 64, NVI = 18;
      int ln_ = lane; asm volatile("" : "+v"(ln_));
      st.nk = NKI - 4 * w; st.nk = st.nk < 0 ? 0 : (st.nk > 4 ? 4 : st.nk); st.nv = NVI - 3 * w; st.nv = st.nv < 0 ? 0 : (st.nv > 3 ? 3 : st.nv);
#pragma unroll
      for (int e = 0; e < 4; ++e) { const int q = (4 * w + e) * 64 + ln_, rho = q / KROWCH, c = q % KROWCH; const bool ok = rho < 64 && c < KCH; const unsigned kr = (unsigned)swap23(rho & 63);
          if (MODE == 0) { const bool two = c >= 16;
              st.koff[e] = !ok ? (unsigned)WS_KN : (two ? (unsigned)WS_KR2 + ((unsigned)(brow + kr) * 2048u + 8u * (c - 16)) * 2u : (unsigned)WS_KN + ((unsigned)(brow + kr) * 2048u + (unsigned)h * 128u + 8u * c) * 2u); }
          else st.koff[e] = !ok ? (unsigned)WS_AKV : (unsigned)WS_AKV + ((unsigned)(brow + kr) * 256u + 8u * c) * 2u; }
#pragma unroll
      for (int e = 0; e < 3; ++e) { const int q = (3 * w + e) * 64 + ln_, d = q / 9, c = q % 9; const bool ok = d < 128 && c < 8;
          const unsigned vb = MODE == 0 ? (unsigned)WS_VT + (unsigned)(h * 128) * (unsigned)(M * 2) : (unsigned)WS_VTA;
          st.voff[e] = !ok ? vb : vb + (unsigned)d * (unsigned)(M * 2) + ((unsigned)brow + 8u * c) * 2u; } }
#define ATT_ADVANCE() do { _Pragma("unroll") for (int e = 0; e < 4; ++e) st.koff[e] += (MODE == 0 ? 64u * 4096u : 64u * 512u); _Pragma("unroll") for (int e = 0; e < 3; ++e) st.voff[e] += 128u; } while (0)
#define ATT_TARGET(i_, vs_) do { st.ldsk = (unsigned)(unsigned long long)(lds + ((i_) & 1) * KREG) + 4 * w * 1024; st.ldsv = (unsigned)(unsigned long long)(lds + V_OFF + (vs_) * VREG) + 3 * w * 1024; } while (0)
#define ATT_POS(i_) do { if (MODE == 1 && tid < 64) { const int* pos_ = POSP + brow + 64 * (i_); const int pk = pos_[tid]; posk[((i_) & 1) * 64 + tid] = pk; int mx = pk; \
            _Pragma("unroll") for (int o_ = 1; o_ < 64; o_ <<= 1) { const int y = __shfl_xor(mx, o_); mx = mx > y ? mx : y; } \
            if (tid == 0) farf[(i_) & 1] = mx; } } while (0)
    f32x16 o[4];
#pragma unroll
    for (int d = 0; d < 4; ++d)
#pragma unroll
        for (int r = 0; r < 16; ++r) o[d][r] = 0.f;
    float ninit = 0.f, lrun = 0.f;
    constexpr float THR = 8.0f;
    __syncthreads();
    if (MODE == 1) bias_far = rb2[127 * 16 + qhead];
    { const bf16* qp = MODE == 0 ? QG + (brow + tq) * 3072 + qhead * 192 + 8 * hh : QG + (brow + tq) * 2048 + qhead * 128 + 8 * hh;
#pragma unroll
      for (int s = 0; s < KSTEPS; ++s) qf[s] = *(const bf16x8*)(qp + 16 * s); }
    ATT_TARGET(0, 0); st.k<0>(); st.k<1>(); st.k<2>(); st.k<3>(); st.v<0>(); st.v<1>(); st.v<2>(); ATT_POS(0); ATT_ADVANCE();
    asm volatile("s_waitcnt vmcnt(0)" ::: "memory"); __syncthreads();
    const int tmin = MODE == 0 ? q0 + 32 * w : q0;
    constexpr int PF = 3;
    constexpr bool STAG = MODE == 0;
    f32x16 sa[2]; bf16x8 fr[PF];
#define ATT_S(ii_, DMA_) do { const LAS unsigned char* kbuf_ = lds + ((ii_) & 1) * KREG; const unsigned kbase_ = (unsigned)(unsigned long long)(kbuf_ + l32 * KP + hh * 16); \
        SPre<0, KSTEPS, KP, PF>::run(fr, kbase_); \
        float ni_ = ninit; asm volatile("" : "+v"(ni_));     \
        if (MODE == 0) { _Pragma("unroll") for (int kb = 0; kb < 2; ++kb) _Pragma("unroll") for (int r = 0; r < 16; ++r) sa[kb][r] = ni_; } \
        else { const bool far_ = __builtin_amdgcn_readfirstlane(minposq - farf[(ii_) & 1]) >= 128; \
            _Pragma("unroll") for (int kb = 0; kb < 2; ++kb) _Pragma("unroll") for (int g = 0; g < 2; ++g) { float bia[8]; \
                _Pragma("unroll") for (int e = 0; e < 8; ++e) bia[e] = bias_far; \
                if (!far_) { const LAS int* pp = posk + ((ii_) & 1) * 64 + 32 * kb + 16 * g + 8 * hh; \
                    _Pragma("unroll") for (int e = 0; e < 8; ++e) { int rel = posq - pp[e]; rel = rel < 0 ? 0 : (rel > 127 ? 127 : rel); bia[e] = rb2[rel * 16 + qhead]; } } \
                _Pragma("unroll") for (int e = 0; e < 8; ++e) sa[kb][8 * g + e] = bia[e] + ni_; \
                __builtin_amdgcn_sched_barrier(0); } } \
        SStep<0, KSTEPS, KP, PF, DMA_>::run(fr, sa, qf, kbase_, st); } while (0)
#define ATT_SOFT(ii_) do { const int key0_ = 64 * (ii_); \
        if (MODE == 0) { if (key0_ + 63 > tmin) { \
            _Pragma("unroll") for (int kb = 0; kb < 2; ++kb) _Pragma("unroll") for (int r = 0; r < 16; ++r) { const int key = key0_ + 32 * kb + 16 * (r >> 3) + 8 * hh + (r & 7); const float xv = sa[kb][r]; sa[kb][r] = key > tq ? -__builtin_inff() : xv; } } } \
        else { const v2u wds = *(const LAS v2u*)(bmp + (2 * w + (l32 >> 4)) * 64 + 2 * (ii_)); \
            _Pragma("unroll") for (int kb = 0; kb < 2; ++kb) { const int wdh = (int)((kb == 0 ? wds.x : wds.y) >> (8 * hh)); \
                _Pragma("unroll") for (int r = 0; r < 16; ++r) { const int mk = __builtin_amdgcn_sbfe(wdh, 16 * (r >> 3) + (r & 7), 1); const float xv = sa[kb][r];     \
                    sa[kb][r] = __builtin_bit_cast(float, (__builtin_bit_cast(int, xv) & mk) | ((int)0xff800000 & ~mk)); } } } \
        float mloc = sa[0][0]; \
        _Pragma("unroll") for (int kb = 0; kb < 2; ++kb) _Pragma("unroll") for (int r = 0; r < 16; ++r) mloc = fmaxf(mloc, sa[kb][r]); \
        mloc = fmaxf(mloc, __shfl_xor(mloc, 32)); \
        if ((ii_) == 0 || __any(mloc > THR)) {               \
            const float delta = (ii_) == 0 ? (mloc > -1.0e30f ? mloc : 0.f) : fmaxf(mloc, 0.f), alpha = __builtin_amdgcn_exp2f(-delta); \
            ninit -= delta; lrun *= alpha; \
            _Pragma("unroll") for (int kb = 0; kb < 2; ++kb) _Pragma("unroll") for (int r = 0; r < 16; ++r) sa[kb][r] -= delta; \
            _Pragma("unroll") for (int d = 0; d < 4; ++d) _Pragma("unroll") for (int r = 0; r < 16; ++r) o[d][r] *= alpha; } \
        float psum = 0.f; \
        _Pragma("unroll") for (int kb = 0; kb < 2; ++kb) _Pragma("unroll") for (int r = 0; r < 16; ++r) { const float p = __builtin_amdgcn_exp2f(sa[kb][r]); sa[kb][r] = p; psum += p; } \
        lrun += psum; \
          \
        _Pragma("unroll") for (int ks = 0; ks < 4; ++ks) { v4u pk; \
            _Pragma("unroll") for (int e = 0; e < 4; ++e) pk[e] = pg8::cvt_pk_bf16(sa[ks >> 1][8 * (ks & 1) + 2 * e], sa[ks >> 1][8 * (ks & 1) + 2 * e + 1]); \
            pf[ks] = __builtin_bit_cast(bf16x8, pk); } } while (0)
#define ATT_PV(vs_) do { const unsigned vbase_ = (unsigned)(unsigned long long)(lds + V_OFF + (vs_) * VREG + l32 * VP + hh * 16); PVPre<0, PF>::run(fr, vbase_); PVStep<0, PF>::run(fr, o, pf, vbase_); } while (0)
    bf16x8 pf[4];
    int vs = 0;
    for (int i = 0; i < nt; ++i) {
        const int vn = vs == 2 ? 0 : vs + 1, vp = vs == 0 ? 2 : vs - 1;
        ATT_TARGET(i + 1, vn); if (i + 1 < nt) ATT_POS(i + 1);
        if (!STAG || w < 4) { ATT_S(i, true); ATT_SOFT(i); ATT_PV(vs); }
        else { st.k<0>(); st.k<1>(); st.k<2>(); st.k<3>(); st.v<0>(); st.v<1>(); st.v<2>();
            if (i > 0) { ATT_SOFT(i - 1); ATT_PV(vp); }
            ATT_S(i, false); }
        ATT_ADVANCE();
        asm volatile("s_waitcnt vmcnt(0)" ::: "memory"); __syncthreads();
        vs = vn;
    }
    if (STAG && w >= 4) { const int vl = vs == 0 ? 2 : vs - 1; ATT_SOFT(nt - 1); ATT_PV(vl); }
#undef ATT_S
#undef ATT_SOFT
#undef ATT_PV
    { const float lt = lrun + __shfl_xor(lrun, 32), inv = 16.0f / lt;
      int tq2 = tq; asm volatile("" : "+v"(tq2));
      const unsigned oo = (unsigned)(b * SEQ + tq2) * 4096u + (MODE == 0 ? 2048u + (unsigned)h * 128u : (unsigned)qhead * 128u);
      unsigned char* op = (unsigned char*)MIX + oo;
#pragma unroll
      for (int d = 0; d < 4; ++d)
#pragma unroll
          for (int g = 0; g < 4; ++g) { int wv = 0; wv = __builtin_amdgcn_cvt_pk_fp8_f32(o[d][4 * g] * inv, o[d][4 * g + 1] * inv, wv, false); wv = __builtin_amdgcn_cvt_pk_fp8_f32(o[d][4 * g + 2] * inv, o[d][4 * g + 3] * inv, wv, true);
              *(unsigned*)(op + 32 * d + 8 * g + 4 * hh) = (unsigned)wv; } }
}
#undef ATT_ADVANCE
#undef ATT_TARGET
#undef ATT_POS
}

__device__ __forceinline__ void indexer_unit(Frame& F, int b, int t0) {
    constexpr int KP = 272, KTILE = 64 * KP;
    const int tid = F.tid, lane = F.lane, w = F.wave, l32 = lane & 31, hh = lane >> 5;
    LAS unsigned char* lds = F.lds;
    const bf16* IQ = (const bf16*)(F.ws + WS_IQ); const bf16* IKX = (const bf16*)(F.ws + WS_IKX); const float* IW = (const float*)(F.ws + WS_IW); float* SC = (float*)(F.ws + WS_SC);
    const size_t brow = (size_t)b * SEQ, m0 = brow + t0 + 2 * w;
    att::bf16x8 af[2][8]; float wt[2][16];
#pragma unroll
    for (int tt = 0; tt < 2; ++tt) {
#pragma unroll
        for (int s = 0; s < 8; ++s) af[tt][s] = *(const att::bf16x8*)(IQ + (m0 + tt) * 4096 + l32 * 128 + 16 * s + 8 * hh);
#pragma unroll
        for (int g = 0; g < 4; ++g) { const f32x4 v = *(const f32x4*)(IW + (m0 + tt) * 32 + 8 * g + 4 * hh); wt[tt][4 * g] = v[0]; wt[tt][4 * g + 1] = v[1]; wt[tt][4 * g + 2] = v[2]; wt[tt][4 * g + 3] = v[3]; }
    }
    const int nt = (t0 + 16 + 63) / 64;
    v4u st[2];
#define IDX_LOAD(i_) do { _Pragma("unroll") for (int e = 0; e < 2; ++e) { const int q = tid + 512 * e, rho = q >> 4, c = q & 15; st[e] = *(const v4u*)(IKX + (brow + 64 * (i_) + rho) * 256 + 8 * c); } } while (0)
#define IDX_STORE(i_) do { _Pragma("unroll") for (int e = 0; e < 2; ++e) { const int q = tid + 512 * e, rho = q >> 4, c = q & 15; *(LAS v4u*)(lds + ((i_) & 1) * KTILE + rho * KP + c * 16) = st[e]; } } while (0)
    __syncthreads();
    IDX_LOAD(0); IDX_STORE(0);
    __syncthreads();
    for (int i = 0; i < nt; ++i) {
        if (i + 1 < nt) IDX_LOAD(i + 1);
        const LAS unsigned char* kbuf = lds + (i & 1) * KTILE;
#pragma unroll
        for (int kb = 0; kb < 2; ++kb) {
            att::bf16x8 bfr[8];
#pragma unroll
            for (int s = 0; s < 8; ++s) bfr[s] = *(const LAS att::bf16x8*)(kbuf + (32 * kb + l32) * KP + (2 * s + hh) * 16);
            float sc[2];
#pragma unroll
            for (int tt = 0; tt < 2; ++tt) {
                att::f32x16 acc;
#pragma unroll
                for (int r = 0; r < 16; ++r) acc[r] = 0.f;
#pragma unroll
                for (int s = 0; s < 8; ++s) acc = __builtin_amdgcn_mfma_f32_32x32x16_bf16(af[tt][s], bfr[s], acc, 0, 0, 0);
                float x = 0.f;
#pragma unroll
                for (int r = 0; r < 16; ++r) x += wt[tt][r] * fmaxf(acc[r], 0.f);
                sc[tt] = x + __shfl_xor(x, 32);
            }
            SC[(m0 + hh) * SEQ + 64 * i + 32 * kb + l32] = hh ? sc[1] : sc[0];
        }
        if (i + 1 < nt) IDX_STORE(i + 1);
        __syncthreads();
    }
#undef IDX_LOAD
#undef IDX_STORE
}
__device__ __forceinline__ void av_transpose(Frame& F, int tile) {
    const bf16* AKV = (const bf16*)(F.ws + WS_AKV); bf16* VTA = (bf16*)(F.ws + WS_VTA);
    LAS unsigned short* T = (LAS unsigned short*)F.lds;
    __syncthreads();
#pragma unroll
    for (int e = 0; e < 2; ++e) { const int tok = F.tid & 63, c = (F.tid >> 6) + 8 * e; const v4u v = *(const v4u*)(AKV + (size_t)(64 * tile + tok) * 256 + 128 + 8 * c);
#pragma unroll
        for (int k = 0; k < 4; ++k) { T[(8 * c + 2 * k) * 72 + tok] = (unsigned short)(v[k] & 0xffffu); T[(8 * c + 2 * k + 1) * 72 + tok] = (unsigned short)(v[k] >> 16); } }
    __syncthreads();
    { const int d = F.tid >> 2, part = F.tid & 3; const LAS v4u* s = (const LAS v4u*)(T + d * 72 + 16 * part);
      v4u* dst = (v4u*)(VTA + (size_t)d * M + 64 * tile + 16 * part); dst[0] = s[0]; dst[1] = s[1]; }
    __syncthreads();
}

struct Args { const float* in[21]; float* out; unsigned char* ws; int ph_lo, ph_hi; };
__global__ void __launch_bounds__(NWAVES * 64, 2) skel_fwd(Args args) {
    extern __shared__ __attribute__((aligned(16))) unsigned char lds[];
    Frame F;
    F.lds = (LAS unsigned char*)lds;
    F.MISC = (volatile LAS unsigned*)(F.lds + MISC_OFF);
    F.tid = threadIdx.x; F.lane = F.tid & 63; F.wave = __builtin_amdgcn_readfirstlane(F.tid >> 6);
    F.G = gridDim.x; { const int bx = blockIdx.x; F.vcu = (F.G % 8 == 0) ? (bx % 8) * (F.G / 8) + bx / 8 : bx; }
    F.ws = args.ws; F.ctl = (gu32*)(args.ws + WS_CTL); F.out = args.out;
#pragma unroll
    for (int i = 0; i < 21; ++i) F.in[i] = args.in[i];
    for (int u = F.tid; u < (LDS_BYTES - LDSCTL_OFF) / 4; u += NWAVES * 64) ((LAS unsigned*)(F.lds + LDSCTL_OFF))[u] = 0u;
    __syncthreads();
    XcdBarrier bar; bar.bar = (unsigned*)(F.ctl + CW_BAR); bar.x = 0; bar.st = nullptr;
    const int lo = args.ph_lo, hi = args.ph_hi;
    if (hi - lo > 1) bar = xcd_barrier_post((unsigned*)(F.ctl + CW_BAR), F.MISC + 8);
#define IN(k) (lo <= (k) && (k) < hi)
#define SEAM(k) do { if (IN(k) && IN((k) + 1)) xcd_barrier(bar); } while (0)
    unsigned char* ws = args.ws;

    if (IN(0)) { p0_prologue(F); SEAM(0); }
    if (IN(1)) { p1_modulate(F); SEAM(1); }
    if (IN(2)) {
        pg8::Gemm g{(const bf16*)(ws + WS_U), (const bf16*)(ws + WS_WIN), D, D}; pg8::StaticOrder S; S.init(M, NIN, F.G, (int)blockIdx.x);
        pg8::EpiProj E{(bf16*)(ws + WS_AQ), (bf16*)(ws + WS_AKV), (bf16*)(ws + WS_IQ), (bf16*)(ws + WS_IKX), (bf16*)(ws + WS_QL), (bf16*)(ws + WS_KVL),
                       (float*)(ws + WS_IW), (float*)(ws + WS_RSQQ), (float*)(ws + WS_RSQK), (const float*)(ws + WS_ROPE), (bf16*)(ws + WS_KR2)};
        pg8::gemm_phase<pg8::EpiProj, pg8::StaticOrder, true, true>(F.lds + RING_OFF, g, S, E);
        SEAM(2);
    }
    if (IN(3)) {
        { pg8::Gemm g{(const bf16*)(ws + WS_QL), (const bf16*)(ws + WS_WUQ), 512, 512}; pg8::StaticOrder S; S.init(M, 3072, F.G, (int)blockIdx.x);
          pg8::EpiUp<true> E{(bf16*)(ws + WS_QB), 3072, (const float*)(ws + WS_RSQQ), (const float*)(ws + WS_ROPE)};
          pg8::gemm_phase<pg8::EpiUp<true>, pg8::StaticOrder, true, true, true>(F.lds + RING_OFF, g, S, E); }
        { pg8::Gemm g{(const bf16*)(ws + WS_KVL), (const bf16*)(ws + WS_WUKV), 256, 256}; pg8::StaticOrder S; S.init(M, 2048, F.G, (int)blockIdx.x);
          pg8::EpiUp<false> E{(bf16*)(ws + WS_KN), 2048, (const float*)(ws + WS_RSQK), nullptr};
          pg8::gemm_phase<pg8::EpiUp<false>, pg8::StaticOrder, true, true, true>(F.lds + RING_OFF, g, S, E); }
        { pg8::Gemm g{(const bf16*)(ws + WS_WUKV) + (size_t)2048 * 256, (const bf16*)(ws + WS_KVL), 256, 256}; pg8::StaticOrder S; S.init(2048, M, F.G, (int)blockIdx.x);
          pg8::EpiVT E{(bf16*)(ws + WS_VT), (const float*)(ws + WS_RSQK)};
          pg8::gemm_phase<pg8::EpiVT, pg8::StaticOrder, true, true, true>(F.lds + RING_OFF, g, S, E); }
        __syncthreads();
        if (blockIdx.x < 128) av_transpose(F, (int)blockIdx.x);
        for (int P = F.vcu; P < 256; P += F.G)     { const int b = P >> 6, j = P & 63; for (int k = 0; k < 2; ++k) indexer_unit(F, b, 16 * (k ? 127 - j : j)); }
        SEAM(3);
    }
    if (IN(4)) {
        for (int P = F.vcu; P < 256; P += F.G)     { const int b = P >> 6, h = (P >> 2) & 15, j = P & 3; for (int k = 0; k < 2; ++k) att::attn_unit<0>(F, b, h, 256 * (k ? 7 - j : j), 0); }
        __syncthreads();
        for (int P = F.vcu; P < 256; P += F.G)     { const int b = P >> 6, j = P & 63;
            __syncthreads();
            for (int k = 0; k < 2; ++k) att::dsa_topk(F, b, 16 * (k ? 127 - j : j), k);
            for (int k = 0; k < 2; ++k) att::attn_unit<1>(F, b, 0, 16 * (k ? 127 - j : j), k); }
        SEAM(4);
    }
    if (IN(5)) {
        pg8::Gemm g{(const bf16*)(ws + WS_MIX), (const bf16*)(ws + WS_WO), D / 2, D / 2};     pg8::StaticOrder S; S.init(M, D, F.G, (int)blockIdx.x);
        pg8::EpiZ E{F.in[I_X], (float*)(ws + WS_Z1), (const float*)(ws + WS_MOD) + 2 * 4096, ALPHA, 1.0f / 2048.0f};
        pg8::gemm_phase<pg8::EpiZ, pg8::StaticOrder, true, true, true>(F.lds + RING_OFF, g, S, E);
        SEAM(5);
    }
    if (IN(6)) { p6_ln1(F); SEAM(6); }
    if (IN(7)) {
        pg8::Gemm g{(const bf16*)(ws + WS_U), (const bf16*)(ws + WS_WGU), D, D}; pg8::StaticOrder S; S.init(M, NGU, F.G, (int)blockIdx.x);
        pg8::EpiPlain E{(bf16*)(ws + WS_GU), NGU};
        pg8::gemm_phase<pg8::EpiPlain, pg8::StaticOrder, true, true>(F.lds + RING_OFF, g, S, E);
        SEAM(7);
    }
    if (IN(8)) { p8_hpass(F); SEAM(8); }
    if (IN(9)) {
        pg8::Gemm g{(const bf16*)(ws + WS_H), (const bf16*)(ws + WS_WD), FF, FF}; pg8::StaticOrder S; S.init(M, D, F.G, (int)blockIdx.x);
        pg8::EpiZ E{(const float*)(ws + WS_X1), F.out, (const float*)(ws + WS_MOD) + 5 * 4096, ALPHA, 1.0f};
        pg8::gemm_phase<pg8::EpiZ, pg8::StaticOrder, true, true>(F.lds + RING_OFF, g, S, E);
        SEAM(9);
    }
    if (IN(10)) { p10_ln2(F); }
#undef IN
#undef SEAM
}

extern "C" void kernel_launch(void* const* d_in, const int* in_sizes, int n_in, void* d_out, int out_size, void* d_ws, size_t ws_size, hipStream_t stream) {
    static int grid = 0;
    if (grid == 0) {
        if (n_in != 21 || in_sizes[0] != M * D || out_size != M * D || ws_size < WS_END) { fprintf(stderr, "kernel_launch: unexpected shapes (n_in %d, in0 %d, out %d, ws %zu); nothing launched\n", n_in, n_in > 0 ? in_sizes[0] : -1, out_size, ws_size); grid = -1; return; }
        int dev = 0, cus = 0, per_cu = 0;
        if (hipGetDevice(&dev) != hipSuccess || hipDeviceGetAttribute(&cus, hipDeviceAttributeMultiprocessorCount, dev) != hipSuccess) { grid = -1; return; }
        if (hipFuncSetAttribute((const void*)skel_fwd, hipFuncAttributeMaxDynamicSharedMemorySize, LDS_BYTES) != hipSuccess) { fprintf(stderr, "kernel_launch: hipFuncSetAttribute failed\n"); grid = -1; return; }
        if (hipOccupancyMaxActiveBlocksPerMultiprocessor(&per_cu, (const void*)skel_fwd, NWAVES * 64, LDS_BYTES) != hipSuccess || per_cu < 1)
            fprintf(stderr, "kernel_launch: note: occupancy query reports %d workgroups per CU\n", per_cu);
        (void)hipGetLastError();
        grid = cus;
    }
    if (grid < 0) return;
    if (hipMemsetAsync((char*)d_ws + WS_CTL, 0, CTL_ZERO_BYTES, stream) != hipSuccess) return;
    Args a{};
    for (int i = 0; i < 21; ++i) a.in[i] = (const float*)d_in[i];
    a.out = (float*)d_out; a.ws = (unsigned char*)d_ws;
#if MK_ONE_LAUNCH
    a.ph_lo = 0; a.ph_hi = N_PHASES;
    hipLaunchKernelGGL(skel_fwd, dim3(grid), dim3(NWAVES * 64), LDS_BYTES, stream, a);
#else
    for (int p = 0; p < N_PHASES; ++p) { a.ph_lo = p; a.ph_hi = p + 1; hipLaunchKernelGGL(skel_fwd, dim3(grid), dim3(NWAVES * 64), LDS_BYTES, stream, a); }
#endif
}
```

Baseline: 3.434 ms.

## Drop X1 and KR2 buffers, recompute LN1 in epilogue, simplify attention pipeline

The LN1 pass now stores only per-row mean and rstd instead of the full f32 X1 tensor. The down-projection epilogue rebuilds the normalised residual from Z1 using those stats and the LN1 gain and bias. The KR2 copy of the rotary key is removed, and attention loads that key directly from the IKX buffer with per-element stride. The staggered two-wave-group attention schedule with triple-buffered V is replaced by a simpler double-buffered K+V loop, which cuts LDS use but may lose overlap between softmax and MFMA.

After: 3.422 ms. Within noise of the previous version (-0.3%).

```diff
diff --git a/kernel.hip b/kernel.hip
--- a/kernel.hip
+++ b/kernel.hip
@@ -60,7 +60,7 @@
 
 struct EpiProj {
     static constexpr bool PERM = true, AFTER_DRAIN = false;
-    bf16_t *AQ, *AKV, *IQ, *IKX, *QL, *KVL; float *IW, *RSQQ, *RSQK; const float* ROPE; bf16_t* KR2;
+    bf16_t *AQ, *AKV, *IQ, *IKX, *QL, *KVL; float *IW, *RSQQ, *RSQK; const float* ROPE;
     __device__ __forceinline__ void operator()(const f32x4 (&acc)[2][2][4][2], const Unit& u, int wr, int wc, int fr, int fq) const {
         const int pn = u.pn; bf16_t* dst; int pitch, coff, kind = 0; unsigned ropemask = 0u;
         if (pn < 8) { dst = AQ; pitch = 2048; coff = pn * 256; }
@@ -82,7 +82,6 @@
                     if ((ropemask >> (2 * bj + (wc >> 1))) & 1u) rope8(v0, v1, ROPE + ((size_t)row * 32 + i0) * 2);
                     if (kind == 1 || kind == 2) ss += (v0[0] * v0[0] + v0[1] * v0[1]) + (v0[2] * v0[2] + v0[3] * v0[3]) + (v1[0] * v1[0] + v1[1] * v1[1]) + (v1[2] * v1[2] + v1[3] * v1[3]);
                     if (kind == 3 && bj == 1 && wc == 2) { float* iw = IW + (size_t)row * 32 + 8 * fq; *(f32x4*)iw = v0; *(f32x4*)(iw + 4) = v1; }
-                    if (kind == 3 && bj == 1 && wc < 2) *(u32x4*)(KR2 + (size_t)row * 2048 + lc0) = pack8(v0, v1);
                     if (kind == 1 || kind == 2) {
                         int w0 = 0, w1 = 0; w0 = __builtin_amdgcn_cvt_pk_fp8_f32(v0[0], v0[1], w0, false); w0 = __builtin_amdgcn_cvt_pk_fp8_f32(v0[2], v0[3], w0, true);
                         w1 = __builtin_amdgcn_cvt_pk_fp8_f32(v1[0], v1[1], w1, false); w1 = __builtin_amdgcn_cvt_pk_fp8_f32(v1[2], v1[3], w1, true);
@@ -145,26 +144,27 @@
     }
 };
 
-struct EpiZ {
+template <bool LNR, int ASH> struct EpiZ {
     static constexpr bool PERM = false, AFTER_DRAIN = false;
-    const float* R; float* Z; const float* gate; float alpha, ascale;
+    const float* R; float* Z; const float* gate;
+    static constexpr float alpha = 1.189207115002721f, ascale = 1.0f / (float)(1 << ASH);
+    const float* RS; const float* LG; const float* LB;
     __device__ __forceinline__ void operator()(const f32x4 (&acc)[2][2][4][2], const Unit& u, int wr, int wc, int fr, int fq) const {
         const int row0 = u.pm * BM + wr * 64 + fr, col0 = u.pn * BM + wc * 32 + 4 * fq;
         const float* gp = gate + (size_t)((u.pm * BM) >> 11) * 24576 + col0;
-        f32x4 gv[2][2];
 #pragma unroll
         for (int bj = 0; bj < 2; ++bj)
 #pragma unroll
-            for (int n = 0; n < 2; ++n) gv[bj][n] = (*(const f32x4*)(gp + bj * HALF + 16 * n) + 1.0f) * ascale;
-#pragma unroll
-        for (int ai = 0; ai < 2; ++ai)
-#pragma unroll
-            for (int m = 0; m < 4; ++m) { const size_t ro = (size_t)(row0 + ai * HALF + m * 16) * 4096 + col0;
-#pragma unroll
-                for (int bj = 0; bj < 2; ++bj)
-#pragma unroll
-                    for (int n = 0; n < 2; ++n) { const f32x4 r = *(const f32x4*)(R + ro + bj * HALF + 16 * n);
-                        *(f32x4*)(Z + ro + bj * HALF + 16 * n) = r * alpha + gv[bj][n] * acc[ai][bj][m][n]; } }
+            for (int n = 0; n < 2; ++n) {
+                const f32x4 gv = (*(const f32x4*)(gp + bj * HALF + 16 * n) + 1.0f) * ascale; f32x4 lg = gv, lb = gv;
+                if (LNR) { lg = *(const f32x4*)(LG + col0 + bj * HALF + 16 * n) * alpha; lb = *(const f32x4*)(LB + col0 + bj * HALF + 16 * n) * alpha; }
+#pragma unroll
+                for (int ai = 0; ai < 2; ++ai)
+#pragma unroll
+                    for (int m = 0; m < 4; ++m) { const int row = row0 + ai * HALF + m * 16; const size_t ro = (size_t)row * 4096 + col0 + bj * HALF + 16 * n;
+                        const f32x4 r = *(const f32x4*)(R + ro); f32x4 res;
+                        if (LNR) { typedef float f32x2 __attribute__((ext_vector_type(2))); const f32x2 ms = *(const f32x2*)(RS + 2 * (size_t)row); res = (r - ms.x) * ms.y * lg + lb; } else res = r * alpha;
+                        *(f32x4*)(Z + ro) = res + gv * acc[ai][bj][m][n]; } }
     }
 };
 
@@ -306,17 +306,17 @@
 
 constexpr size_t MiB = 1u << 20;
 constexpr size_t WS_CTL = 0, CTL_ZERO_BYTES = 1 * MiB;
-constexpr size_t WS_MOD = 1 * MiB, WS_ROPE = 2 * MiB, WS_RSQQ = 4 * MiB, WS_RSQK = 4 * MiB + 512 * 1024, WS_IW = 5 * MiB, WS_VTA = 6 * MiB;
+constexpr size_t WS_MOD = 1 * MiB, WS_ROPE = 2 * MiB, WS_RSQQ = 4 * MiB, WS_RSQK = 4 * MiB + 512 * 1024, WS_IW = 5 * MiB, WS_VTA = 6 * MiB, WS_RS1 = 4 * MiB + 768 * 1024  ;
 constexpr size_t WS_WIN = 8 * MiB, WS_WUQ = 72 * MiB, WS_WUKV = 78 * MiB, WS_WO = 82 * MiB, WS_WGU = 114 * MiB, WS_WD = 286 * MiB;
 constexpr size_t WS_U = 372 * MiB, WS_AQ = 436 * MiB, WS_AKV = 468 * MiB, WS_IQ = 472 * MiB, WS_IKX = 536 * MiB, WS_QL = 540 * MiB, WS_KVL = 556 * MiB;
 constexpr size_t WS_QB = 564 * MiB, WS_KV = 612 * MiB, WS_KN = 612 * MiB, WS_VT = 644 * MiB, WS_SC = 676 * MiB, WS_MIX = 740 * MiB, WS_Z1 = 804 * MiB, WS_X1 = 932 * MiB;
-constexpr size_t WS_GU = 436 * MiB  , WS_H = 1060 * MiB, WS_KR2 = 1232 * MiB  , WS_END = 1264 * MiB;
+constexpr size_t WS_GU = 436 * MiB  , WS_H = 1060 * MiB, WS_END = 1232 * MiB;
 static_assert(WS_GU + (size_t)M * NGU * 2 <= WS_X1, "GU overlay");
 constexpr int CW_TMO = 0, CW_CODE = 1, CW_BAR = 4096;
 
 constexpr int RING_OFF = 0, RING_BYTES = 131072;
-constexpr int LDSCTL_OFF = 157696, MISC_OFF = LDSCTL_OFF + 320;
-constexpr int LDS_BYTES = 160768;
+constexpr int LDSCTL_OFF = 135168, MISC_OFF = LDSCTL_OFF + 320;
+constexpr int LDS_BYTES = 147456;
 
 #define GAS __attribute__((address_space(1)))
 #define LAS __attribute__((address_space(3)))
@@ -555,16 +555,16 @@
 }
 __device__ __forceinline__ void p6_ln1(Frame& F) {
     const int gw = F.vcu * NWAVES + F.wave, NGW = F.G * NWAVES; const float* mod = (const float*)(F.ws + WS_MOD); bf16* U = (bf16*)(F.ws + WS_U);
-    const float* Z1 = (const float*)(F.ws + WS_Z1); float* X1 = (float*)(F.ws + WS_X1);
+    const float* Z1 = (const float*)(F.ws + WS_Z1); float* RS1 = (float*)(F.ws + WS_RS1);
     for (int m = gw; m < M; m += NGW) { const float* mb = mod + (size_t)(m >> 11) * 24576; const f32x4* zr = (const f32x4*)(Z1 + (size_t)m * D) + F.lane;
         f32x4 v[16];
 #pragma unroll
         for (int j = 0; j < 16; ++j) v[j] = zr[64 * j];
         float mean, rstd; ln_stats(v, mean, rstd);
+        if (F.lane == 0) *(f32x2*)(RS1 + 2 * (size_t)m) = (f32x2){mean, rstd};
 #pragma unroll
         for (int j = 0; j < 16; ++j) { const f32x4 gg = *((const f32x4*)F.in[I_LN1G] + F.lane + 64 * j), bb = *((const f32x4*)F.in[I_LN1B] + F.lane + 64 * j);
             const f32x4 x1 = (v[j] - mean) * rstd * gg + bb;
-            *((f32x4*)(X1 + (size_t)m * D) + F.lane + 64 * j) = x1;
             const f32x4 sh = *((const f32x4*)(mb + 3 * 4096) + F.lane + 64 * j), sc = *((const f32x4*)(mb + 4 * 4096) + F.lane + 64 * j);
             const f32x4 o = x1 * (sc + 1.0f) + sh; v2u w; w.x = pk2(o[0], o[1]); w.y = pk2(o[2], o[3]);
             *((v2u*)(U + (size_t)m * D) + F.lane + 64 * j) = w; } }
@@ -607,8 +607,8 @@
 typedef float f32x16 __attribute__((ext_vector_type(16)));
 typedef short bf16x8 __attribute__((ext_vector_type(8)));
 constexpr int VP = 144;
-constexpr int KREG = 32768, VREG = 24576, V_OFF = 2 * KREG;
-constexpr int X_OFF = V_OFF + 3 * VREG;
+constexpr int KREG = 32768, BUF_STRIDE = 57344;
+constexpr int X_OFF = 2 * BUF_STRIDE;
 __device__ __forceinline__ int swap23(int r) { return (r & ~12) | ((r & 4) << 1) | ((r & 8) >> 1); }
 __device__ __forceinline__ unsigned sortable(float f) { const unsigned u = __builtin_bit_cast(unsigned, f); return (u & 0x80000000u) ? ~u : (u | 0x80000000u); }
 
@@ -616,30 +616,30 @@
 template <int N> __device__ __forceinline__ void lgkm_wait(bf16x8& d) { asm volatile("s_waitcnt lgkmcnt(%1)" : "+v"(d) : "n"(N)); }
 struct Stg {
     const unsigned char* base;
-    unsigned koff[4], voff[3];
+    unsigned koff[4], kstep[4], voff[3];
     unsigned ldsk, ldsv;
     int nk, nv;
     template <int E> __device__ __forceinline__ void k() { if (E < nk) __builtin_amdgcn_global_load_lds((const unsigned*)(base + koff[E]), (LAS unsigned*)(unsigned long long)(ldsk + E * 1024), 16, 0, 0); }
     template <int E> __device__ __forceinline__ void v() { if (E < nv) __builtin_amdgcn_global_load_lds((const unsigned*)(base + voff[E]), (LAS unsigned*)(unsigned long long)(ldsv + E * 1024), 16, 0, 0); }
 };
-template <int N, int KSTEPS, int KP, int PF, bool DMA> struct SStep {
-    static __device__ __forceinline__ void run(bf16x8 (&fr)[PF], f32x16 (&sa)[2], const bf16x8 (&qf)[KSTEPS], unsigned base, Stg& st) {
+template <int N, int KSTEPS, int KP, int PF> struct SStep {
+    static __device__ __forceinline__ void run(bf16x8 (&fr)[PF], f32x16 (&sa)[2], const bf16x8 (&qf)[KSTEPS], unsigned base, Stg& st, bool more) {
         constexpr int NMM = 2 * KSTEPS, kb = N / KSTEPS, s = N % KSTEPS, GAP = NMM / 4;
         lgkm_wait<((NMM - N < PF) ? NMM - N : PF) - 1>(fr[N % PF]);
         sa[kb] = __builtin_amdgcn_mfma_f32_32x32x16_bf16(fr[N % PF], qf[s], sa[kb], 0, 0, 0);
         if constexpr (N + PF < NMM) lds_rd128<32 * ((N + PF) / KSTEPS) * KP + 32 * ((N + PF) % KSTEPS)>(fr[N % PF], base);
-        if constexpr (DMA && N % 2 == 1 && N < 8) st.template k<N / 2>();
-        if constexpr (DMA && N % 2 == 1 && N >= 8 && N < 14) st.template v<(N - 8) / 2>();
-        if constexpr (N + 1 < NMM) SStep<N + 1, KSTEPS, KP, PF, DMA>::run(fr, sa, qf, base, st);
+        if constexpr (N % 2 == 1 && N < 8) st.template k<N / 2>();
+        if constexpr (N % 2 == 1 && N >= 8 && N < 14) st.template v<(N - 8) / 2>();
+        if constexpr (N + 1 < NMM) SStep<N + 1, KSTEPS, KP, PF>::run(fr, sa, qf, base, st, more);
     }
 };
 template <int N, int PF> struct PVStep {
-    static __device__ __forceinline__ void run(bf16x8 (&fr)[PF], f32x16 (&o)[4], const bf16x8 (&pf)[4], unsigned base) {
+    static __device__ __forceinline__ void run(bf16x8 (&fr)[PF], f32x16 (&o)[4], const bf16x8 (&pf)[4], unsigned base, Stg& st, bool more) {
         constexpr int d = N / 4, ks = N % 4;
         lgkm_wait<((16 - N < PF) ? 16 - N : PF) - 1>(fr[N % PF]);
         o[d] = __builtin_amdgcn_mfma_f32_32x32x16_bf16(fr[N % PF], pf[ks], o[d], 0, 0, 0);
         if constexpr (N + PF < 16) lds_rd128<32 * ((N + PF) / 4) * VP + 32 * ((N + PF) % 4)>(fr[N % PF], base);
-        if constexpr (N + 1 < 16) PVStep<N + 1, PF>::run(fr, o, pf, base);
+        if constexpr (N + 1 < 16) PVStep<N + 1, PF>::run(fr, o, pf, base, st, more);
     }
 };
 template <int N, int KSTEPS, int KP, int PF> struct SPre { static __device__ __forceinline__ void run(bf16x8 (&fr)[PF], unsigned base) {
@@ -688,7 +688,7 @@
 template <int MODE> __device__ __forceinline__ void attn_unit(Frame& F, int b, int h, int q0, int slot) {
     constexpr int KD = MODE == 0 ? 192 : 128, KCH = KD / 8, KP = (KCH + 1) * 16, KSTEPS = KD / 16, KTILE = 64 * KP;
     constexpr int KROWCH = KCH + 1;
-    static_assert(64 * KP <= KREG && 128 * VP <= VREG, "tile buffers");
+    static_assert(64 * KP <= KREG && KREG + 128 * VP <= BUF_STRIDE, "tile buffers");
     const int tid = F.tid, lane = F.lane, w = F.wave, l32 = lane & 31, hh = lane >> 5;
     LAS unsigned char* lds = F.lds;
     unsigned long long wsl_ = (unsigned long long)F.ws; asm volatile("" : "+s"(wsl_));
@@ -715,14 +715,15 @@
 #pragma unroll
       for (int e = 0; e < 4; ++e) { const int q = (4 * w + e) * 64 + ln_, rho = q / KROWCH, c = q % KROWCH; const bool ok = rho < 64 && c < KCH; const unsigned kr = (unsigned)swap23(rho & 63);
           if (MODE == 0) { const bool two = c >= 16;
-              st.koff[e] = !ok ? (unsigned)WS_KN : (two ? (unsigned)WS_KR2 + ((unsigned)(brow + kr) * 2048u + 8u * (c - 16)) * 2u : (unsigned)WS_KN + ((unsigned)(brow + kr) * 2048u + (unsigned)h * 128u + 8u * c) * 2u); }
-          else st.koff[e] = !ok ? (unsigned)WS_AKV : (unsigned)WS_AKV + ((unsigned)(brow + kr) * 256u + 8u * c) * 2u; }
+              st.koff[e] = !ok ? (unsigned)WS_KN : (two ? (unsigned)WS_IKX + ((unsigned)(brow + kr) * 256u + 128u + 8u * (c - 16)) * 2u : (unsigned)WS_KN + ((unsigned)(brow + kr) * 2048u + (unsigned)h * 128u + 8u * c) * 2u);
+              st.kstep[e] = !ok ? 0u : (two ? 64u * 512u : 64u * 4096u); }
+          else { st.koff[e] = !ok ? (unsigned)WS_AKV : (unsigned)WS_AKV + ((unsigned)(brow + kr) * 256u + 8u * c) * 2u; st.kstep[e] = !ok ? 0u : 64u * 512u; } }
 #pragma unroll
       for (int e = 0; e < 3; ++e) { const int q = (3 * w + e) * 64 + ln_, d = q / 9, c = q % 9; const bool ok = d < 128 && c < 8;
           const unsigned vb = MODE == 0 ? (unsigned)WS_VT + (unsigned)(h * 128) * (unsigned)(M * 2) : (unsigned)WS_VTA;
           st.voff[e] = !ok ? vb : vb + (unsigned)d * (unsigned)(M * 2) + ((unsigned)brow + 8u * c) * 2u; } }
-#define ATT_ADVANCE() do { _Pragma("unroll") for (int e = 0; e < 4; ++e) st.koff[e] += (MODE == 0 ? 64u * 4096u : 64u * 512u); _Pragma("unroll") for (int e = 0; e < 3; ++e) st.voff[e] += 128u; } while (0)
-#define ATT_TARGET(i_, vs_) do { st.ldsk = (unsigned)(unsigned long long)(lds + ((i_) & 1) * KREG) + 4 * w * 1024; st.ldsv = (unsigned)(unsigned long long)(lds + V_OFF + (vs_) * VREG) + 3 * w * 1024; } while (0)
+#define ATT_ADVANCE() do { _Pragma("unroll") for (int e = 0; e < 4; ++e) st.koff[e] += st.kstep[e]; _Pragma("unroll") for (int e = 0; e < 3; ++e) st.voff[e] += 128u; } while (0)
+#define ATT_TARGET(i_) do { const unsigned tb_ = (unsigned)(unsigned long long)(lds + ((i_) & 1) * BUF_STRIDE); st.ldsk = tb_ + 4 * w * 1024; st.ldsv = tb_ + KREG + 3 * w * 1024; } while (0)
 #define ATT_POS(i_) do { if (MODE == 1 && tid < 64) { const int* pos_ = POSP + brow + 64 * (i_); const int pk = pos_[tid]; posk[((i_) & 1) * 64 + tid] = pk; int mx = pk; \
             _Pragma("unroll") for (int o_ = 1; o_ < 64; o_ <<= 1) { const int y = __shfl_xor(mx, o_); mx = mx > y ? mx : y; } \
             if (tid == 0) farf[(i_) & 1] = mx; } } while (0)
@@ -738,64 +739,91 @@
     { const bf16* qp = MODE == 0 ? QG + (brow + tq) * 3072 + qhead * 192 + 8 * hh : QG + (brow + tq) * 2048 + qhead * 128 + 8 * hh;
 #pragma unroll
       for (int s = 0; s < KSTEPS; ++s) qf[s] = *(const bf16x8*)(qp + 16 * s); }
-    ATT_TARGET(0, 0); st.k<0>(); st.k<1>(); st.k<2>(); st.k<3>(); st.v<0>(); st.v<1>(); st.v<2>(); ATT_POS(0); ATT_ADVANCE();
+    ATT_TARGET(0); st.k<0>(); st.k<1>(); st.k<2>(); st.k<3>(); st.v<0>(); st.v<1>(); st.v<2>(); ATT_POS(0); ATT_ADVANCE();
     asm volatile("s_waitcnt vmcnt(0)" ::: "memory"); __syncthreads();
     const int tmin = MODE == 0 ? q0 + 32 * w : q0;
-    constexpr int PF = 3;
-    constexpr bool STAG = MODE == 0;
-    f32x16 sa[2]; bf16x8 fr[PF];
-#define ATT_S(ii_, DMA_) do { const LAS unsigned char* kbuf_ = lds + ((ii_) & 1) * KREG; const unsigned kbase_ = (unsigned)(unsigned long long)(kbuf_ + l32 * KP + hh * 16); \
-        SPre<0, KSTEPS, KP, PF>::run(fr, kbase_); \
-        float ni_ = ninit; asm volatile("" : "+v"(ni_));     \
-        if (MODE == 0) { _Pragma("unroll") for (int kb = 0; kb < 2; ++kb) _Pragma("unroll") for (int r = 0; r < 16; ++r) sa[kb][r] = ni_; } \
-        else { const bool far_ = __builtin_amdgcn_readfirstlane(minposq - farf[(ii_) & 1]) >= 128; \
-            _Pragma("unroll") for (int kb = 0; kb < 2; ++kb) _Pragma("unroll") for (int g = 0; g < 2; ++g) { float bia[8]; \
-                _Pragma("unroll") for (int e = 0; e < 8; ++e) bia[e] = bias_far; \
-                if (!far_) { const LAS int* pp = posk + ((ii_) & 1) * 64 + 32 * kb + 16 * g + 8 * hh; \
-                    _Pragma("unroll") for (int e = 0; e < 8; ++e) { int rel = posq - pp[e]; rel = rel < 0 ? 0 : (rel > 127 ? 127 : rel); bia[e] = rb2[rel * 16 + qhead]; } } \
-                _Pragma("unroll") for (int e = 0; e < 8; ++e) sa[kb][8 * g + e] = bia[e] + ni_; \
-                __builtin_amdgcn_sched_barrier(0); } } \
-        SStep<0, KSTEPS, KP, PF, DMA_>::run(fr, sa, qf, kbase_, st); } while (0)
-#define ATT_SOFT(ii_) do { const int key0_ = 64 * (ii_); \
-        if (MODE == 0) { if (key0_ + 63 > tmin) { \
-            _Pragma("unroll") for (int kb = 0; kb < 2; ++kb) _Pragma("unroll") for (int r = 0; r < 16; ++r) { const int key = key0_ + 32 * kb + 16 * (r >> 3) + 8 * hh + (r & 7); const float xv = sa[kb][r]; sa[kb][r] = key > tq ? -__builtin_inff() : xv; } } } \
-        else { const v2u wds = *(const LAS v2u*)(bmp + (2 * w + (l32 >> 4)) * 64 + 2 * (ii_)); \
-            _Pragma("unroll") for (int kb = 0; kb < 2; ++kb) { const int wdh = (int)((kb == 0 ? wds.x : wds.y) >> (8 * hh)); \
-                _Pragma("unroll") for (int r = 0; r < 16; ++r) { const int mk = __builtin_amdgcn_sbfe(wdh, 16 * (r >> 3) + (r & 7), 1); const float xv = sa[kb][r];     \
-                    sa[kb][r] = __builtin_bit_cast(float, (__builtin_bit_cast(int, xv) & mk) | ((int)0xff800000 & ~mk)); } } } \
-        float mloc = sa[0][0]; \
-        _Pragma("unroll") for (int kb = 0; kb < 2; ++kb) _Pragma("unroll") for (int r = 0; r < 16; ++r) mloc = fmaxf(mloc, sa[kb][r]); \
-        mloc = fmaxf(mloc, __shfl_xor(mloc, 32)); \
-        if ((ii_) == 0 || __any(mloc > THR)) {               \
-            const float delta = (ii_) == 0 ? (mloc > -1.0e30f ? mloc : 0.f) : fmaxf(mloc, 0.f), alpha = __builtin_amdgcn_exp2f(-delta); \
-            ninit -= delta; lrun *= alpha; \
-            _Pragma("unroll") for (int kb = 0; kb < 2; ++kb) _Pragma("unroll") for (int r = 0; r < 16; ++r) sa[kb][r] -= delta; \
-            _Pragma("unroll") for (int d = 0; d < 4; ++d) _Pragma("unroll") for (int r = 0; r < 16; ++r) o[d][r] *= alpha; } \
-        float psum = 0.f; \
-        _Pragma("unroll") for (int kb = 0; kb < 2; ++kb) _Pragma("unroll") for (int r = 0; r < 16; ++r) { const float p = __builtin_amdgcn_exp2f(sa[kb][r]); sa[kb][r] = p; psum += p; } \
-        lrun += psum; \
-          \
-        _Pragma("unroll") for (int ks = 0; ks < 4; ++ks) { v4u pk; \
-            _Pragma("unroll") for (int e = 0; e < 4; ++e) pk[e] = pg8::cvt_pk_bf16(sa[ks >> 1][8 * (ks & 1) + 2 * e], sa[ks >> 1][8 * (ks & 1) + 2 * e + 1]); \
-            pf[ks] = __builtin_bit_cast(bf16x8, pk); } } while (0)
-#define ATT_PV(vs_) do { const unsigned vbase_ = (unsigned)(unsigned long long)(lds + V_OFF + (vs_) * VREG + l32 * VP + hh * 16); PVPre<0, PF>::run(fr, vbase_); PVStep<0, PF>::run(fr, o, pf, vbase_); } while (0)
-    bf16x8 pf[4];
-    int vs = 0;
     for (int i = 0; i < nt; ++i) {
-        const int vn = vs == 2 ? 0 : vs + 1, vp = vs == 0 ? 2 : vs - 1;
-        ATT_TARGET(i + 1, vn); if (i + 1 < nt) ATT_POS(i + 1);
-        if (!STAG || w < 4) { ATT_S(i, true); ATT_SOFT(i); ATT_PV(vs); }
-        else { st.k<0>(); st.k<1>(); st.k<2>(); st.k<3>(); st.v<0>(); st.v<1>(); st.v<2>();
-            if (i > 0) { ATT_SOFT(i - 1); ATT_PV(vp); }
-            ATT_S(i, false); }
+        const bool more = i + 1 < nt;
+        ATT_TARGET(i + 1); if (more) ATT_POS(i + 1);
+        const int key0 = 64 * i;
+        {
+            const LAS unsigned char* kbuf = lds + (i & 1) * BUF_STRIDE; const LAS unsigned char* vbuf = kbuf + KREG;
+            constexpr int PF = MODE == 0 ? 4 : 3;
+            const unsigned kbase = (unsigned)(unsigned long long)(kbuf + l32 * KP + hh * 16), vbase = (unsigned)(unsigned long long)(vbuf + l32 * VP + hh * 16);
+            f32x16 sa[2]; bf16x8 fr[PF];
+            SPre<0, KSTEPS, KP, PF>::run(fr, kbase);
+            if (MODE == 0) {
+#pragma unroll
+                for (int kb = 0; kb < 2; ++kb)
+#pragma unroll
+                    for (int r = 0; r < 16; ++r) sa[kb][r] = ninit;
+            } else {
+                const bool far_ = __builtin_amdgcn_readfirstlane(minposq - farf[i & 1]) >= 128;
+#pragma unroll
+                for (int kb = 0; kb < 2; ++kb)
+#pragma unroll
+                    for (int g = 0; g < 2; ++g) { float bia[8];
+#pragma unroll
+                        for (int e = 0; e < 8; ++e) bia[e] = bias_far;
+                        if (!far_) { const LAS int* pp = posk + (i & 1) * 64 + 32 * kb + 16 * g + 8 * hh;
+#pragma unroll
+                            for (int e = 0; e < 8; ++e) { int rel = posq - pp[e]; rel = rel < 0 ? 0 : (rel > 127 ? 127 : rel); bia[e] = rb2[rel * 16 + qhead]; } }
+#pragma unroll
+                        for (int e = 0; e < 8; ++e) sa[kb][8 * g + e] = bia[e] + ninit;
+                        __builtin_amdgcn_sched_barrier(0); }
+            }
+            SStep<0, KSTEPS, KP, PF>::run(fr, sa, qf, kbase, st, more);
+            if (MODE == 0) {
+                if (key0 + 63 > tmin) {
+#pragma unroll
+                    for (int kb = 0; kb < 2; ++kb)
+#pragma unroll
+                        for (int r = 0; r < 16; ++r) { const int key = key0 + 32 * kb + 16 * (r >> 3) + 8 * hh + (r & 7); const float xv = sa[kb][r]; sa[kb][r] = key > tq ? -__builtin_inff() : xv; }
+                }
+            } else {
+                const v2u wds = *(const LAS v2u*)(bmp + (2 * w + (l32 >> 4)) * 64 + 2 * i);
+#pragma unroll
+                for (int kb = 0; kb < 2; ++kb) { const int wdh = (int)((kb == 0 ? wds.x : wds.y) >> (8 * hh));
+#pragma unroll
+                    for (int r = 0; r < 16; ++r) { const int mk = __builtin_amdgcn_sbfe(wdh, 16 * (r >> 3) + (r & 7), 1); const float xv = sa[kb][r];
+                        sa[kb][r] = __builtin_bit_cast(float, (__builtin_bit_cast(int, xv) & mk) | ((int)0xff800000 & ~mk)); } }
+            }
+            float mloc = sa[0][0];
+#pragma unroll
+            for (int kb = 0; kb < 2; ++kb)
+#pragma unroll
+                for (int r = 0; r < 16; ++r) mloc = fmaxf(mloc, sa[kb][r]);
+            mloc = fmaxf(mloc, __shfl_xor(mloc, 32));
+            if (i == 0 || __any(mloc > THR)) {
+                const float delta = i == 0 ? (mloc > -1.0e30f ? mloc : 0.f) : fmaxf(mloc, 0.f), alpha = __builtin_amdgcn_exp2f(-delta);
+                ninit -= delta; lrun *= alpha;
+#pragma unroll
+                for (int kb = 0; kb < 2; ++kb)
+#pragma unroll
+                    for (int r = 0; r < 16; ++r) sa[kb][r] -= delta;
+#pragma unroll
+                for (int d = 0; d < 4; ++d)
+#pragma unroll
+                    for (int r = 0; r < 16; ++r) o[d][r] *= alpha;
+            }
+            float psum = 0.f;
+#pragma unroll
+            for (int kb = 0; kb < 2; ++kb)
+#pragma unroll
+                for (int r = 0; r < 16; ++r) { const float p = __builtin_amdgcn_exp2f(sa[kb][r]); sa[kb][r] = p; psum += p; }
+            lrun += psum;
+            bf16x8 pf[4];
+#pragma unroll
+            for (int ks = 0; ks < 4; ++ks) { v4u pk;
+#pragma unroll
+                for (int e = 0; e < 4; ++e) pk[e] = pg8::cvt_pk_bf16(sa[ks >> 1][8 * (ks & 1) + 2 * e], sa[ks >> 1][8 * (ks & 1) + 2 * e + 1]);
+                pf[ks] = __builtin_bit_cast(bf16x8, pk); }
+            PVPre<0, PF>::run(fr, vbase);
+            PVStep<0, PF>::run(fr, o, pf, vbase, st, more);
+        }
         ATT_ADVANCE();
         asm volatile("s_waitcnt vmcnt(0)" ::: "memory"); __syncthreads();
-        vs = vn;
-    }
-    if (STAG && w >= 4) { const int vl = vs == 0 ? 2 : vs - 1; ATT_SOFT(nt - 1); ATT_PV(vl); }
-#undef ATT_S
-#undef ATT_SOFT
-#undef ATT_PV
+    }
     { const float lt = lrun + __shfl_xor(lrun, 32), inv = 16.0f / lt;
       int tq2 = tq; asm volatile("" : "+v"(tq2));
       const unsigned oo = (unsigned)(b * SEQ + tq2) * 4096u + (MODE == 0 ? 2048u + (unsigned)h * 128u : (unsigned)qhead * 128u);
@@ -900,7 +928,7 @@
     if (IN(2)) {
         pg8::Gemm g{(const bf16*)(ws + WS_U), (const bf16*)(ws + WS_WIN), D, D}; pg8::StaticOrder S; S.init(M, NIN, F.G, (int)blockIdx.x);
         pg8::EpiProj E{(bf16*)(ws + WS_AQ), (bf16*)(ws + WS_AKV), (bf16*)(ws + WS_IQ), (bf16*)(ws + WS_IKX), (bf16*)(ws + WS_QL), (bf16*)(ws + WS_KVL),
-                       (float*)(ws + WS_IW), (float*)(ws + WS_RSQQ), (float*)(ws + WS_RSQK), (const float*)(ws + WS_ROPE), (bf16*)(ws + WS_KR2)};
+                       (float*)(ws + WS_IW), (float*)(ws + WS_RSQQ), (float*)(ws + WS_RSQK), (const float*)(ws + WS_ROPE)};
         pg8::gemm_phase<pg8::EpiProj, pg8::StaticOrder, true, true>(F.lds + RING_OFF, g, S, E);
         SEAM(2);
     }
@@ -930,8 +958,8 @@
     }
     if (IN(5)) {
         pg8::Gemm g{(const bf16*)(ws + WS_MIX), (const bf16*)(ws + WS_WO), D / 2, D / 2};     pg8::StaticOrder S; S.init(M, D, F.G, (int)blockIdx.x);
-        pg8::EpiZ E{F.in[I_X], (float*)(ws + WS_Z1), (const float*)(ws + WS_MOD) + 2 * 4096, ALPHA, 1.0f / 2048.0f};
-        pg8::gemm_phase<pg8::EpiZ, pg8::StaticOrder, true, true, true>(F.lds + RING_OFF, g, S, E);
+        pg8::EpiZ<false, 11> E{F.in[I_X], (float*)(ws + WS_Z1), (const float*)(ws + WS_MOD) + 2 * 4096, nullptr, nullptr, nullptr};
+        pg8::gemm_phase<pg8::EpiZ<false, 11>, pg8::StaticOrder, true, true, true>(F.lds + RING_OFF, g, S, E);
         SEAM(5);
     }
     if (IN(6)) { p6_ln1(F); SEAM(6); }
@@ -944,8 +972,8 @@
     if (IN(8)) { p8_hpass(F); SEAM(8); }
     if (IN(9)) {
         pg8::Gemm g{(const bf16*)(ws + WS_H), (const bf16*)(ws + WS_WD), FF, FF}; pg8::StaticOrder S; S.init(M, D, F.G, (int)blockIdx.x);
-        pg8::EpiZ E{(const float*)(ws + WS_X1), F.out, (const float*)(ws + WS_MOD) + 5 * 4096, ALPHA, 1.0f};
-        pg8::gemm_phase<pg8::EpiZ, pg8::StaticOrder, true, true>(F.lds + RING_OFF, g, S, E);
+        pg8::EpiZ<true, 0> E{(const float*)(ws + WS_Z1), F.out, (const float*)(ws + WS_MOD) + 5 * 4096, (const float*)(ws + WS_RS1), F.in[I_LN1G], F.in[I_LN1B]};
+        pg8::gemm_phase<pg8::EpiZ<true, 0>, pg8::StaticOrder, true, true>(F.lds + RING_OFF, g, S, E);
         SEAM(9);
     }
     if (IN(10)) { p10_ln2(F); }
```
